# Optimization experiments

Hardware: AMD Instinct MI355X
Metric: run time of the kernel (lower is better)

The kernel has to match this reference:

```python
"""One inference step (DEPTH layers) of a hybrid causal decoder trunk, run on a prompt group and a sample group that share the same weights.

Layer (macaron, parallel gated mixers):
  x = x + 0.5 * SwiGLU_1(RMSNorm(x))
  h = RMSNorm(x);  z = h @ w_in  -> [GLU pair (2*CONV_CH) | q | k | v (12 heads x 64 each) | branch gates (2*D_MODEL)]
  A: Conformer convolution: GLU -> causal depthwise conv (width 31) -> LayerNorm over channels -> swish -> pointwise to D_MODEL
  B: dilated sliding-window attention (QK-norm, partial rotary on first 16 of 64 dims, theta 5e5), 3 head groups of 4 heads with
     (window, dilation) = (128,1), (512,4), (2048,16); query t reads t, t-d, ..., t-window (strided keys); head slot h of the
     three groups is combined with weights proportional to each group's softmax denominator -> 4 x 64 -> pointwise to D_MODEL
  x = x + w_out( sigmoid(g_A) * A + sigmoid(g_B) * B )
  x = x + 0.5 * SwiGLU_2(RMSNorm(x))

Inputs:
  x_prompt (BATCH, SEQ, D_MODEL), positions 0..SEQ-1
  x_sample (DEC_BATCH, DEC_SEQ, D_MODEL), positions PAST_LEN..PAST_LEN+DEC_SEQ-1
  cache_k_w{W}, cache_v_w{W}: (DEPTH, DEC_BATCH, min(W, PAST_LEN), 4, 64) keys (normed + rotated) / values of the last
      min(W, PAST_LEN) positions of head group with window W (contiguous per-sequence window buffers)
  state_conv: (DEPTH, DEC_BATCH, 30, CONV_CH) last 30 GLU outputs (depthwise conv inputs)
  weights with a leading DEPTH axis.
Output tuple:
  (y_prompt (BATCH, SEQ, D_MODEL), y_sample (DEC_BATCH, DEC_SEQ, D_MODEL),
   k_w128_p, v_w128_p, k_w512_p, v_w512_p, k_w2048_p, v_w2048_p : (DEPTH, BATCH, min(W, SEQ), 4, 64),
   conv_p : (DEPTH, BATCH, 30, CONV_CH),
   k_w128_s, v_w128_s, k_w512_s, v_w512_s, k_w2048_s, v_w2048_s : (DEPTH, DEC_BATCH, min(W, PAST_LEN + DEC_SEQ), 4, 64),
   conv_s : (DEPTH, DEC_BATCH, 30, CONV_CH))
"""
import functools
import jax, jax.numpy as jnp
from jax import lax

D_MODEL = 1024
BATCH = 4
SEQ = 4096
DEPTH = 1
DEC_BATCH = 128
DEC_SEQ = 4
PAST_LEN = 2048

HEAD_DIM = 64
WINDOWS = (128, 512, 2048)
DILATIONS = (1, 4, 16)
N_GROUPS = 3
HEADS_PER_GROUP = 4
N_HEADS = N_GROUPS * HEADS_PER_GROUP
ATTN_WIDTH = N_HEADS * HEAD_DIM
ATTN_OUT_WIDTH = HEADS_PER_GROUP * HEAD_DIM
ATTN_SCALE = HEAD_DIM ** -0.5
ROT_DIM = HEAD_DIM // 4
ROPE_THETA = 500000.0
CONV_CH = D_MODEL // 2
CONV_WIDTH = 31
D_FF = 256 * ((8 * D_MODEL // 3 + 255) // 256)
NORM_EPS = 1e-6
IN_SPLITS = (CONV_CH, 2 * CONV_CH, 2 * CONV_CH + ATTN_WIDTH, 2 * CONV_CH + 2 * ATTN_WIDTH, 2 * CONV_CH + 3 * ATTN_WIDTH)
IN_WIDTH = 2 * CONV_CH + 3 * ATTN_WIDTH + 2 * D_MODEL


def rmsnorm(x, g):
    xf = x.astype(jnp.float32)
    y = xf * lax.rsqrt(jnp.mean(xf * xf, axis=-1, keepdims=True) + NORM_EPS)
    return (y * g.astype(jnp.float32)).astype(x.dtype)


def swiglu_ffn(x, w_in, w_out):
    gate, up = jnp.split(x @ w_in, 2, axis=-1)
    return (jax.nn.silu(gate) * up) @ w_out


def rotary(x, pos):
    half = ROT_DIM // 2
    inv = jnp.float32(ROPE_THETA) ** (-jnp.arange(half, dtype=jnp.float32) * (2.0 / ROT_DIM))
    ang = pos.astype(jnp.float32)[:, None] * inv[None, :]
    cos = jnp.cos(ang)[:, None, :]
    sin = jnp.sin(ang)[:, None, :]
    xf = x.astype(jnp.float32)
    x1 = xf[..., :half]
    x2 = xf[..., half:ROT_DIM]
    out = jnp.concatenate([x1 * cos - x2 * sin, x2 * cos + x1 * sin, xf[..., ROT_DIM:]], axis=-1)
    return out.astype(x.dtype)


def mix_project(h, pos, w_in, b_gate, q_norm, k_norm):
    """Single combined input projection, partitioned among the conv channels, attention heads and branch gates."""
    u_a, u_b, q, k, v, gates = jnp.split(h @ w_in, list(IN_SPLITS), axis=-1)
    u = u_a * jax.nn.sigmoid(u_b)
    shp = h.shape[:-1] + (N_HEADS, HEAD_DIM)
    q = rotary(rmsnorm(q.reshape(shp), q_norm), pos)
    k = rotary(rmsnorm(k.reshape(shp), k_norm), pos)
    v = v.reshape(shp)
    gates = jax.nn.sigmoid((gates + b_gate).astype(jnp.float32)).astype(h.dtype)
    return u, q, k, v, gates


def conv_branch(conv_in, conv_w, conv_b, ln_g, ln_b, w_conv_out):
    y = lax.conv_general_dilated(conv_in, conv_w[:, None, :], window_strides=(1,), padding="VALID",
                                 dimension_numbers=("NWC", "WIO", "NWC"), feature_group_count=CONV_CH) + conv_b
    yf = y.astype(jnp.float32)
    mu = jnp.mean(yf, axis=-1, keepdims=True)
    var = jnp.mean(jnp.square(yf - mu), axis=-1, keepdims=True)
    yn = ((yf - mu) * lax.rsqrt(var + NORM_EPS) * ln_g.astype(jnp.float32) + ln_b.astype(jnp.float32)).astype(y.dtype)
    return jax.nn.silu(yn) @ w_conv_out


def _with_prev_block(xb):
    prev = jnp.concatenate([jnp.zeros_like(xb[:, :1]), xb[:, :-1]], axis=1)
    return jnp.concatenate([prev, xb], axis=2)


def _band_scores(q, k, window, dil):
    """Strided causal band scores. Position t = (n*blk + i)*dil + r; keys share residue r at subsampled distance 0..blk."""
    b, tp, h, e = q.shape
    blk = window // dil
    nb = tp // window
    qb = q.reshape(b, nb, blk, dil, h, e)
    kb = _with_prev_block(k.reshape(b, nb, blk, dil, h, e))
    s = jnp.einsum("bnidhe,bnjdhe->bnidhj", qb, kb).astype(jnp.float32) * ATTN_SCALE
    i = jnp.arange(blk)[:, None]
    j = jnp.arange(2 * blk)[None, :]
    n = jnp.arange(nb)[:, None, None]
    rel = i + blk - j
    valid = (rel >= 0) & (rel <= blk) & (n * blk + j - blk >= 0)
    s = jnp.where(valid[None, :, :, None, None, :], s, -jnp.inf)
    return s.reshape(b, tp, h, 2 * blk)


def _band_values(p, v, window, dil):
    b, tp, h, e = v.shape
    blk = window // dil
    nb = tp // window
    vb = _with_prev_block(v.reshape(b, nb, blk, dil, h, e))
    pb = p.reshape(b, nb, blk, dil, h, 2 * blk).astype(v.dtype)
    return jnp.einsum("bnidhj,bnjdhe->bnidhe", pb, vb).reshape(b, tp, h, e)


def dilated_attention_prompt(q, k, v):
    b, t = q.shape[:2]
    w_max = max(WINDOWS)
    tp = -(-t // w_max) * w_max
    pad = ((0, 0), (0, tp - t), (0, 0), (0, 0))
    q, k, v = jnp.pad(q, pad), jnp.pad(k, pad), jnp.pad(v, pad)
    groups = list(zip(WINDOWS, DILATIONS))
    scores = [_band_scores(q[:, :, g * HEADS_PER_GROUP:(g + 1) * HEADS_PER_GROUP],
                           k[:, :, g * HEADS_PER_GROUP:(g + 1) * HEADS_PER_GROUP], w, d)
              for g, (w, d) in enumerate(groups)]
    p = jax.nn.softmax(jnp.concatenate(scores, axis=-1), axis=-1)
    outs = []
    off = 0
    for g, (w, d) in enumerate(groups):
        nk = scores[g].shape[-1]
        outs.append(_band_values(p[..., off:off + nk], v[:, :, g * HEADS_PER_GROUP:(g + 1) * HEADS_PER_GROUP], w, d))
        off += nk
    out = functools.reduce(jnp.add, outs)
    return out[:, :t].reshape(b, t, ATTN_OUT_WIDTH)


def dilated_attention_sample(q, k_full, v_full):
    b, s_len = q.shape[:2]
    scores, vals = [], []
    for g, (w, d) in enumerate(zip(WINDOWS, DILATIONS)):
        kf, vf = k_full[g], v_full[g]
        past = kf.shape[1] - s_len
        nk = w // d + 1
        idx = past + jnp.arange(s_len)[:, None] - d * jnp.arange(nk)[None, :]
        valid = idx >= 0
        idxc = jnp.maximum(idx, 0)
        kg = jnp.take(kf, idxc, axis=1)
        vals.append(jnp.take(vf, idxc, axis=1))
        sc = jnp.einsum("bshe,bsjhe->bshj", q[:, :, g * HEADS_PER_GROUP:(g + 1) * HEADS_PER_GROUP], kg)
        sc = sc.astype(jnp.float32) * ATTN_SCALE
        scores.append(jnp.where(valid[None, :, None, :], sc, -jnp.inf))
    p = jax.nn.softmax(jnp.concatenate(scores, axis=-1), axis=-1)
    outs = []
    off = 0
    for g in range(N_GROUPS):
        nk = scores[g].shape[-1]
        outs.append(jnp.einsum("bshj,bsjhe->bshe", p[..., off:off + nk].astype(vals[g].dtype), vals[g]))
        off += nk
    out = functools.reduce(jnp.add, outs)
    return out.reshape(b, s_len, ATTN_OUT_WIDTH)


def merge_branches(a, b_attn, gates, w_attn_out, w_out):
    g_a, g_b = jnp.split(gates, 2, axis=-1)
    return (g_a * a + g_b * (b_attn @ w_attn_out)) @ w_out


def setup_inputs(seed: int = 0) -> dict:
    key = jax.random.key(seed)
    ks = iter(jax.random.split(key, 40))
    nrm = lambda shape, scale: scale * jax.random.normal(next(ks), shape, jnp.float32)
    gain = lambda shape: 1.0 + nrm(shape, 0.02)
    L = DEPTH
    lens = [min(w, PAST_LEN) for w in WINDOWS]
    cshape = lambda n: (L, DEC_BATCH, n, HEADS_PER_GROUP, HEAD_DIM)
    return {
        "x_prompt": nrm((BATCH, SEQ, D_MODEL), 1.0),
        "x_sample": nrm((DEC_BATCH, DEC_SEQ, D_MODEL), 1.0),
        "cache_k_w128": nrm(cshape(lens[0]), 1.0),
        "cache_v_w128": nrm(cshape(lens[0]), 1.0),
        "cache_k_w512": nrm(cshape(lens[1]), 1.0),
        "cache_v_w512": nrm(cshape(lens[1]), 1.0),
        "cache_k_w2048": nrm(cshape(lens[2]), 1.0),
        "cache_v_w2048": nrm(cshape(lens[2]), 1.0),
        "state_conv": nrm((L, DEC_BATCH, CONV_WIDTH - 1, CONV_CH), 0.5),
        "ffn1_norm": gain((L, D_MODEL)),
        "ffn1_w_in": nrm((L, D_MODEL, 2 * D_FF), D_MODEL ** -0.5),
        "ffn1_w_out": nrm((L, D_FF, D_MODEL), D_FF ** -0.5),
        "mix_norm": gain((L, D_MODEL)),
        "w_in": nrm((L, D_MODEL, IN_WIDTH), D_MODEL ** -0.5),
        "b_gate": nrm((L, 2 * D_MODEL), 0.02),
        "q_norm": gain((L, N_HEADS, HEAD_DIM)),
        "k_norm": gain((L, N_HEADS, HEAD_DIM)),
        "conv_w": nrm((L, CONV_WIDTH, CONV_CH), CONV_WIDTH ** -0.5),
        "conv_b": nrm((L, CONV_CH), 0.02),
        "conv_ln_g": gain((L, CONV_CH)),
        "conv_ln_b": nrm((L, CONV_CH), 0.02),
        "w_conv_out": nrm((L, CONV_CH, D_MODEL), CONV_CH ** -0.5),
        "w_attn_out": nrm((L, ATTN_OUT_WIDTH, D_MODEL), ATTN_OUT_WIDTH ** -0.5),
        "w_out": nrm((L, D_MODEL, D_MODEL), D_MODEL ** -0.5),
        "ffn2_norm": gain((L, D_MODEL)),
        "ffn2_w_in": nrm((L, D_MODEL, 2 * D_FF), D_MODEL ** -0.5),
        "ffn2_w_out": nrm((L, D_FF, D_MODEL), D_FF ** -0.5),
    }


def reference(x_prompt, x_sample, cache_k_w128, cache_v_w128, cache_k_w512, cache_v_w512, cache_k_w2048, cache_v_w2048,
              state_conv, ffn1_norm, ffn1_w_in, ffn1_w_out, mix_norm, w_in, b_gate, q_norm, k_norm, conv_w, conv_b,
              conv_ln_g, conv_ln_b, w_conv_out, w_attn_out, w_out, ffn2_norm, ffn2_w_in, ffn2_w_out):
    t = x_prompt.shape[1]
    s_len = x_sample.shape[1]
    pos_p = jnp.arange(t)
    pos_s = PAST_LEN + jnp.arange(s_len)
    cache_k = (cache_k_w128, cache_k_w512, cache_k_w2048)
    cache_v = (cache_v_w128, cache_v_w512, cache_v_w2048)
    new_k_p = [[] for _ in range(N_GROUPS)]
    new_v_p = [[] for _ in range(N_GROUPS)]
    new_k_s = [[] for _ in range(N_GROUPS)]
    new_v_s = [[] for _ in range(N_GROUPS)]
    new_conv_p, new_conv_s = [], []
    xp, xs = x_prompt, x_sample
    for l in range(DEPTH):
        xp = xp + 0.5 * swiglu_ffn(rmsnorm(xp, ffn1_norm[l]), ffn1_w_in[l], ffn1_w_out[l])
        xs = xs + 0.5 * swiglu_ffn(rmsnorm(xs, ffn1_norm[l]), ffn1_w_in[l], ffn1_w_out[l])
        hp = rmsnorm(xp, mix_norm[l])
        hs = rmsnorm(xs, mix_norm[l])
        up, qp, kp, vp, gp = mix_project(hp, pos_p, w_in[l], b_gate[l], q_norm[l], k_norm[l])
        us, qs, ks, vs, gs = mix_project(hs, pos_s, w_in[l], b_gate[l], q_norm[l], k_norm[l])
        conv_in_p = jnp.concatenate([jnp.zeros((up.shape[0], CONV_WIDTH - 1, CONV_CH), up.dtype), up], axis=1)
        conv_in_s = jnp.concatenate([state_conv[l].astype(us.dtype), us], axis=1)
        a_p = conv_branch(conv_in_p, conv_w[l], conv_b[l], conv_ln_g[l], conv_ln_b[l], w_conv_out[l])
        a_s = conv_branch(conv_in_s, conv_w[l], conv_b[l], conv_ln_g[l], conv_ln_b[l], w_conv_out[l])
        new_conv_p.append(conv_in_p[:, -(CONV_WIDTH - 1):])
        new_conv_s.append(conv_in_s[:, -(CONV_WIDTH - 1):])
        b_p = dilated_attention_prompt(qp, kp, vp)
        k_full, v_full = [], []
        for g, w in enumerate(WINDOWS):
            hsl = slice(g * HEADS_PER_GROUP, (g + 1) * HEADS_PER_GROUP)
            kf = jnp.concatenate([cache_k[g][l].astype(ks.dtype), ks[:, :, hsl]], axis=1)
            vf = jnp.concatenate([cache_v[g][l].astype(vs.dtype), vs[:, :, hsl]], axis=1)
            k_full.append(kf)
            v_full.append(vf)
            keep_p = min(w, t)
            keep_s = min(w, PAST_LEN + s_len)
            new_k_p[g].append(kp[:, t - keep_p:, hsl])
            new_v_p[g].append(vp[:, t - keep_p:, hsl])
            new_k_s[g].append(kf[:, kf.shape[1] - keep_s:])
            new_v_s[g].append(vf[:, vf.shape[1] - keep_s:])
        b_s = dilated_attention_sample(qs, k_full, v_full)
        xp = xp + merge_branches(a_p, b_p, gp, w_attn_out[l], w_out[l])
        xs = xs + merge_branches(a_s, b_s, gs, w_attn_out[l], w_out[l])
        xp = xp + 0.5 * swiglu_ffn(rmsnorm(xp, ffn2_norm[l]), ffn2_w_in[l], ffn2_w_out[l])
        xs = xs + 0.5 * swiglu_ffn(rmsnorm(xs, ffn2_norm[l]), ffn2_w_in[l], ffn2_w_out[l])
    return (xp, xs,
            jnp.stack(new_k_p[0]), jnp.stack(new_v_p[0]), jnp.stack(new_k_p[1]), jnp.stack(new_v_p[1]),
            jnp.stack(new_k_p[2]), jnp.stack(new_v_p[2]), jnp.stack(new_conv_p),
            jnp.stack(new_k_s[0]), jnp.stack(new_v_s[0]), jnp.stack(new_k_s[1]), jnp.stack(new_v_s[1]),
            jnp.stack(new_k_s[2]), jnp.stack(new_v_s[2]), jnp.stack(new_conv_s))
```

## Files before the change

### kernel.hip

```cpp
#include <hip/hip_runtime.h>
#include <cstdio>
#include <cstdint>
namespace pg8 {
#define PG8_LAS __attribute__((address_space(3)))
typedef unsigned short bf16_t;
typedef short bf16x8 __attribute__((ext_vector_type(8)));
typedef float f32x4 __attribute__((ext_vector_type(4)));
typedef unsigned u32x4 __attribute__((ext_vector_type(4)));
constexpr int BM = 256, BK = 64, HALF = 128, HTB = HALF * BK * 2  , STAGE_BYTES = 8 * HTB, NXCD = 8, WGM = 8;

__host__ __device__ __forceinline__ int lds_byte(int r, int c) { const int st = (r >> 4) * 2 + (c >> 5), rr = r & 15, cc = c & 31, ob = rr * 64 + cc * 2; return st * 1024 + (ob ^ (((ob >> 9) & 1) << 5)); }
__host__ __device__ __forceinline__ void stage_rc(int b, int& R, int& C) { const int st = b / 1024, sb = b % 1024, swz = sb ^ (((sb >> 9) & 1) << 5); R = (st >> 1) * 16 + swz / 64; C = (st & 1) * 32 + (swz % 64) / 2; }
__host__ __device__ __forceinline__ int perm32(int rho) { const int n = rho >> 4, i = rho & 15; return 8 * (i >> 2) + 4 * n + (i & 3); }

struct Unit { int pm, pn; };
struct Gemm { const bf16_t* A; const bf16_t* Bt; int M, N, K; };

struct StaticOrder {
    int nM, nN, nwg, G, c;
    __host__ __device__ void init(int M, int N, int G_, int c_) { nM = M / BM; nN = N / BM; nwg = nM * nN; G = G_; c = c_; }
    __host__ __device__ bool next(int i, Unit& u) const {
        const long L = (long)i * G + c; if (L >= nwg) return false;
        int wgid = (int)L; { const int q = nwg / NXCD, r = nwg % NXCD, xcd = wgid % NXCD, off = wgid / NXCD; wgid = (xcd < r ? xcd * (q + 1) : r * (q + 1) + (xcd - r) * q) + off; }
        const int nig = WGM * nN, gid = wgid / nig, fm = gid * WGM, gsz = (nM - fm) < WGM ? (nM - fm) : WGM;
        u.pm = fm + ((wgid % nig) % gsz); u.pn = (wgid % nig) / gsz; return true;
    }
    __device__ __forceinline__ void a_ready(const Unit&) const {}
    __device__ __forceinline__ void done(const Unit&) const {}
};

__device__ __forceinline__ unsigned cvt_pk_bf16(float lo, float hi) { unsigned r; asm volatile("v_cvt_pk_bf16_f32 %0, %1, %2" : "=v"(r) : "v"(lo), "v"(hi)); return r; }
typedef float f32x2 __attribute__((ext_vector_type(2)));
typedef unsigned u32x2 __attribute__((ext_vector_type(2)));
constexpr float NEPS = 1e-6f;
__device__ __forceinline__ float sigmoid_f(float x) { return __builtin_amdgcn_rcpf(1.f + __builtin_amdgcn_exp2f(-1.4426950408889634f * x)); }
__device__ __forceinline__ float silu_f(float x) { return x * sigmoid_f(x); }
__device__ __forceinline__ float bf2f(unsigned short h) { return __builtin_bit_cast(float, (unsigned)h << 16); }
__device__ __forceinline__ float bflo(unsigned w) { return __builtin_bit_cast(float, w << 16); }
__device__ __forceinline__ float bfhi(unsigned w) { return __builtin_bit_cast(float, w & 0xffff0000u); }

struct EpiSwiGLU {
    static constexpr bool PERM = false, AFTER_DRAIN = false;
    const float* rss; bf16_t* O;
    __device__ __forceinline__ void operator()(const f32x4 (&acc)[2][2][4][2], const Unit& u, int wr, int wc, int fr, int fq) const {
        const int row0 = u.pm * BM + wr * 64 + fr, col0 = u.pn * 128 + wc * 32 + 8 * fq;
#pragma unroll
        for (int ai = 0; ai < 2; ++ai)
#pragma unroll
            for (int m = 0; m < 4; ++m) {
                const int row = row0 + ai * HALF + m * 16;
                const float r = __builtin_amdgcn_rsqf(rss[row] * (1.f / 1024.f) + NEPS);
                float o[8];
#pragma unroll
                for (int n = 0; n < 2; ++n)
#pragma unroll
                    for (int e = 0; e < 4; ++e) o[4 * n + e] = silu_f(acc[ai][0][m][n][e] * r) * (acc[ai][1][m][n][e] * r);
                u32x4 w; w.x = cvt_pk_bf16(o[0], o[1]); w.y = cvt_pk_bf16(o[2], o[3]); w.z = cvt_pk_bf16(o[4], o[5]); w.w = cvt_pk_bf16(o[6], o[7]);
                *(u32x4*)(O + (size_t)row * 2816 + col0) = w;
            }
    }
};

template <bool NEXT> struct EpiResid {
    static constexpr bool PERM = false, AFTER_DRAIN = false;
    const float* base_p; const float* base_s; float* out; bf16_t* outb; float* rss; float alpha;
    __device__ __forceinline__ void operator()(const f32x4 (&acc)[2][2][4][2], const Unit& u, int wr, int wc, int fr, int fq) const {
        const int row0 = u.pm * BM + wr * 64 + fr, col0 = u.pn * BM + wc * 32 + 8 * fq;
        const float* base = (u.pm < 64) ? base_p : base_s;
#pragma unroll
        for (int ai = 0; ai < 2; ++ai)
#pragma unroll
            for (int m = 0; m < 4; ++m) {
                const int row = row0 + ai * HALF + m * 16; float ss = 0.f;
#pragma unroll
                for (int bj = 0; bj < 2; ++bj) {
                    const size_t off = (size_t)row * 1024 + col0 + bj * HALF;
                    const f32x4 b0 = *(const f32x4*)(base + off), b1 = *(const f32x4*)(base + off + 4);
                    const f32x4 v0 = b0 + acc[ai][bj][m][0] * alpha, v1 = b1 + acc[ai][bj][m][1] * alpha;
                    *(f32x4*)(out + off) = v0; *(f32x4*)(out + off + 4) = v1;
                    if (NEXT) {
                        u32x4 w; w.x = cvt_pk_bf16(v0[0], v0[1]); w.y = cvt_pk_bf16(v0[2], v0[3]); w.z = cvt_pk_bf16(v1[0], v1[1]); w.w = cvt_pk_bf16(v1[2], v1[3]);
                        *(u32x4*)(outb + off) = w;
                        ss += (v0[0] * v0[0] + v0[1] * v0[1]) + (v0[2] * v0[2] + v0[3] * v0[3]) + (v1[0] * v1[0] + v1[1] * v1[1]) + (v1[2] * v1[2] + v1[3] * v1[3]);
                    }
                }
                if (NEXT) { ss += __shfl_xor(ss, 16); ss += __shfl_xor(ss, 32); if (fq == 0) unsafeAtomicAdd(rss + row, ss); }
            }
    }
};

struct EpiGateA {
    static constexpr bool PERM = false, AFTER_DRAIN = false;
    const bf16_t* gates; float* tmp;
    __device__ __forceinline__ void operator()(const f32x4 (&acc)[2][2][4][2], const Unit& u, int wr, int wc, int fr, int fq) const {
        const int row0 = u.pm * BM + wr * 64 + fr, col0 = u.pn * BM + wc * 32 + 8 * fq;
#pragma unroll
        for (int ai = 0; ai < 2; ++ai)
#pragma unroll
            for (int m = 0; m < 4; ++m) {
                const int row = row0 + ai * HALF + m * 16;
#pragma unroll
                for (int bj = 0; bj < 2; ++bj) {
                    const int c = col0 + bj * HALF;
                    const u32x4 g = *(const u32x4*)(gates + (size_t)row * 2048 + c);
                    f32x4 v0 = acc[ai][bj][m][0], v1 = acc[ai][bj][m][1];
                    v0[0] *= bflo(g.x); v0[1] *= bfhi(g.x); v0[2] *= bflo(g.y); v0[3] *= bfhi(g.y);
                    v1[0] *= bflo(g.z); v1[1] *= bfhi(g.z); v1[2] *= bflo(g.w); v1[3] *= bfhi(g.w);
                    *(f32x4*)(tmp + (size_t)row * 1024 + c) = v0; *(f32x4*)(tmp + (size_t)row * 1024 + c + 4) = v1;
                }
            }
    }
};
struct EpiGateB {
    static constexpr bool PERM = false, AFTER_DRAIN = false;
    const bf16_t* gates; const float* tmp; bf16_t* mix;
    __device__ __forceinline__ void operator()(const f32x4 (&acc)[2][2][4][2], const Unit& u, int wr, int wc, int fr, int fq) const {
        const int row0 = u.pm * BM + wr * 64 + fr, col0 = u.pn * BM + wc * 32 + 8 * fq;
#pragma unroll
        for (int ai = 0; ai < 2; ++ai)
#pragma unroll
            for (int m = 0; m < 4; ++m) {
                const int row = row0 + ai * HALF + m * 16;
#pragma unroll
                for (int bj = 0; bj < 2; ++bj) {
                    const int c = col0 + bj * HALF;
                    const u32x4 g = *(const u32x4*)(gates + (size_t)row * 2048 + 1024 + c);
                    const f32x4 t0 = *(const f32x4*)(tmp + (size_t)row * 1024 + c), t1 = *(const f32x4*)(tmp + (size_t)row * 1024 + c + 4);
                    f32x4 v0 = acc[ai][bj][m][0], v1 = acc[ai][bj][m][1];
                    v0[0] = t0[0] + v0[0] * bflo(g.x); v0[1] = t0[1] + v0[1] * bfhi(g.x); v0[2] = t0[2] + v0[2] * bflo(g.y); v0[3] = t0[3] + v0[3] * bfhi(g.y);
                    v1[0] = t1[0] + v1[0] * bflo(g.z); v1[1] = t1[1] + v1[1] * bfhi(g.z); v1[2] = t1[2] + v1[2] * bflo(g.w); v1[3] = t1[3] + v1[3] * bfhi(g.w);
                    u32x4 w; w.x = cvt_pk_bf16(v0[0], v0[1]); w.y = cvt_pk_bf16(v0[2], v0[3]); w.z = cvt_pk_bf16(v1[0], v1[1]); w.w = cvt_pk_bf16(v1[2], v1[3]);
                    *(u32x4*)(mix + (size_t)row * 1024 + c) = w;
                }
            }
    }
};

struct EpiIn {
    static constexpr bool PERM = false, AFTER_DRAIN = false;
    const float* rss; bf16_t *U, *Q, *G; const float *b_gate, *qk_norm, *rot; float* out;
    static constexpr size_t O_KP0 = 17301504;
    __device__ __forceinline__ void operator()(const f32x4 (&acc)[2][2][4][2], const Unit& u, int wr, int wc, int fr, int fq) const {
        const int row0 = u.pm * BM + wr * 64 + fr; const int pn = u.pn; const bool samp = u.pm >= 64;
        if (pn < 4) {
            const int col0 = pn * 128 + wc * 32 + 8 * fq;
#pragma unroll
            for (int ai = 0; ai < 2; ++ai)
#pragma unroll
                for (int m = 0; m < 4; ++m) {
                    const int row = row0 + ai * HALF + m * 16; const float r = __builtin_amdgcn_rsqf(rss[row] * (1.f / 1024.f) + NEPS);
                    float o[8];
#pragma unroll
                    for (int n = 0; n < 2; ++n)
#pragma unroll
                        for (int e = 0; e < 4; ++e) o[4 * n + e] = (acc[ai][0][m][n][e] * r) * sigmoid_f(acc[ai][1][m][n][e] * r);
                    u32x4 w; w.x = cvt_pk_bf16(o[0], o[1]); w.y = cvt_pk_bf16(o[2], o[3]); w.z = cvt_pk_bf16(o[4], o[5]); w.w = cvt_pk_bf16(o[6], o[7]);
                    *(u32x4*)(U + (size_t)row * 512 + col0) = w;
                    float* cp = nullptr;
                    if (!samp) { const int t = row & 4095, b = row >> 12; if (t >= 4066) cp = out + 22806528 + ((size_t)(b * 30 + (t - 4066))) * 512 + col0; }
                    else { const int sr = row - 16384; cp = out + 199028736 + ((size_t)((sr >> 2) * 30 + 26 + (sr & 3))) * 512 + col0; }
                    if (cp) { *(f32x4*)cp = (f32x4){o[0], o[1], o[2], o[3]}; *(f32x4*)(cp + 4) = (f32x4){o[4], o[5], o[6], o[7]}; }
                }
        } else if (pn < 13) {
            const int kind = (pn - 4) / 3, g = (pn - 4) % 3;
            const int W = 128 << (2 * g);
            const int hcol = (4 * g + wc) * 64;
            int dim0[2][2];
#pragma unroll
            for (int n = 0; n < 2; ++n) { dim0[0][n] = (kind < 2 && fq < 2) ? 4 * fq + 8 * n : 8 * fq + 4 * n; dim0[1][n] = 32 + 8 * fq + 4 * n; }
            f32x4 gn[2][2];
            if (kind < 2) { const float* nw = qk_norm + kind * 768 + hcol;
#pragma unroll
                for (int bj = 0; bj < 2; ++bj)
#pragma unroll
                    for (int n = 0; n < 2; ++n) gn[bj][n] = *(const f32x4*)(nw + dim0[bj][n]); }
            bf16_t* dstb = Q + (size_t)kind * ((size_t)16896 * 768);
            size_t okp = 17301504, oks = 22867968;
            for (int gg = 0; gg < g; ++gg) { okp += (size_t)2 * 4 * (128 << (2 * gg)) * 256; oks += (size_t)2 * 128 * (128 << (2 * gg)) * 256; }
            if (kind == 2) { okp += (size_t)4 * W * 256; oks += (size_t)128 * W * 256; }
#pragma unroll
            for (int ai = 0; ai < 2; ++ai)
#pragma unroll
                for (int m = 0; m < 4; ++m) {
                    const int row = row0 + ai * HALF + m * 16; const float r = __builtin_amdgcn_rsqf(rss[row] * (1.f / 1024.f) + NEPS);
                    f32x4 v[2][2];
#pragma unroll
                    for (int bj = 0; bj < 2; ++bj)
#pragma unroll
                        for (int n = 0; n < 2; ++n) v[bj][n] = acc[ai][bj][m][n] * r;
                    int posidx, b, tt; float* cdst = nullptr;
                    if (!samp) { tt = row & 4095; b = row >> 12; posidx = tt; if (kind >= 1 && tt >= 4096 - W) cdst = out + okp + ((size_t)(b * W + (tt - (4096 - W))) * 4 + wc) * 64; }
                    else { const int sr = row - 16384; b = sr >> 2; tt = sr & 3; posidx = 4096 + tt; if (kind >= 1) cdst = out + oks + ((size_t)(b * W + (W - 4 + tt)) * 4 + wc) * 64; }
                    if (kind < 2) {
                        float ss = 0.f;
#pragma unroll
                        for (int bj = 0; bj < 2; ++bj)
#pragma unroll
                            for (int n = 0; n < 2; ++n) ss += (v[bj][n][0] * v[bj][n][0] + v[bj][n][1] * v[bj][n][1]) + (v[bj][n][2] * v[bj][n][2] + v[bj][n][3] * v[bj][n][3]);
                        ss += __shfl_xor(ss, 16); ss += __shfl_xor(ss, 32);
                        const float rn = __builtin_amdgcn_rsqf(ss * (1.f / 64.f) + NEPS);
#pragma unroll
                        for (int bj = 0; bj < 2; ++bj)
#pragma unroll
                            for (int n = 0; n < 2; ++n) v[bj][n] = v[bj][n] * rn * gn[bj][n];
                        if (fq < 2) {
                            const f32x4 cs = *(const f32x4*)(rot + (size_t)posidx * 16 + 4 * fq), sn = *(const f32x4*)(rot + (size_t)posidx * 16 + 8 + 4 * fq);
                            const f32x4 x1 = v[0][0], x2 = v[0][1];
                            v[0][0] = x1 * cs - x2 * sn; v[0][1] = x2 * cs + x1 * sn;
                        }
                        if (kind == 0) {
#pragma unroll
                            for (int bj = 0; bj < 2; ++bj)
#pragma unroll
                                for (int n = 0; n < 2; ++n) v[bj][n] = v[bj][n] * (0.125f * 1.4426950408889634f);
                        }
                    }
#pragma unroll
                    for (int bj = 0; bj < 2; ++bj)
#pragma unroll
                        for (int n = 0; n < 2; ++n) {
                            u32x2 w; w.x = cvt_pk_bf16(v[bj][n][0], v[bj][n][1]); w.y = cvt_pk_bf16(v[bj][n][2], v[bj][n][3]);
                            *(u32x2*)(dstb + (size_t)row * 768 + hcol + dim0[bj][n]) = w;
                            if (cdst) *(f32x4*)(cdst + dim0[bj][n]) = v[bj][n];
                        }
                }
        } else {
            const int col0 = (pn - 13) * 256 + wc * 32 + 8 * fq;
            f32x4 bv[2][2];
#pragma unroll
            for (int bj = 0; bj < 2; ++bj)
#pragma unroll
                for (int n = 0; n < 2; ++n) bv[bj][n] = *(const f32x4*)(b_gate + col0 + bj * HALF + 4 * n);
#pragma unroll
            for (int ai = 0; ai < 2; ++ai)
#pragma unroll
                for (int m = 0; m < 4; ++m) {
                    const int row = row0 + ai * HALF + m * 16; const float r = __builtin_amdgcn_rsqf(rss[row] * (1.f / 1024.f) + NEPS);
#pragma unroll
                    for (int bj = 0; bj < 2; ++bj) {
                        float o[8];
#pragma unroll
                        for (int n = 0; n < 2; ++n)
#pragma unroll
                            for (int e = 0; e < 4; ++e) o[4 * n + e] = sigmoid_f(acc[ai][bj][m][n][e] * r + bv[bj][n][e]);
                        u32x4 w; w.x = cvt_pk_bf16(o[0], o[1]); w.y = cvt_pk_bf16(o[2], o[3]); w.z = cvt_pk_bf16(o[4], o[5]); w.w = cvt_pk_bf16(o[6], o[7]);
                        *(u32x4*)(G + (size_t)row * 2048 + col0 + bj * HALF) = w;
                    }
                }
        }
    }
};
template <class Epi, class Sched, bool ALIGN_EPI = false, bool SP2 = false>
__device__ __forceinline__ void gemm_phase(PG8_LAS unsigned char* lds, const Gemm g, const Sched& S, const Epi& E) {
    const int tid = threadIdx.x, wid = __builtin_amdgcn_readfirstlane(tid >> 6), lane = tid & 63, wr = wid >> 2, wc = wid & 3, fr = lane & 15, fq = lane >> 4;
    const int K = g.K, nt = K / BK;
    unsigned voffA[2], voffB[2];
#pragma unroll
    for (int i = 0; i < 2; ++i) { int R, C; stage_rc(tid * 16 + i * 8192, R, C); const int Rb = Epi::PERM ? ((R & ~31) + perm32(R & 31)) : R;
        voffA[i] = (unsigned)(R * K + C) * 2u; voffB[i] = (unsigned)(Rb * K + C) * 2u; }
    const size_t kstep = (size_t)(BK * 2);
    const size_t hstep = (size_t)HALF * K * 2;
    const size_t tstep = 2 * hstep;
    const unsigned ldsw = (unsigned)wid * 1024u;
    const int aoff = lds_byte(wr * 64 + fr, fq * 8), boff = lds_byte(wc * 32 + fr, fq * 8);
#define PG8_SA(b, h) (((b) * 2 + (h)) * HTB)
#define PG8_SB(b, h) ((4 + (b) * 2 + (h)) * HTB)
#define PG8_STAGE(bufoff, gbase, voff) do { _Pragma("unroll") for (int _i = 0; _i < 2; ++_i) \
        __builtin_amdgcn_global_load_lds((const unsigned*)((const char*)(gbase) + (voff)[_i]), (PG8_LAS unsigned*)(lds + (bufoff) + ldsw + _i * 8192), 16, 0, 0); } while (0)
#define PG8_LDA(dst, b, h) do { _Pragma("unroll") for (int m = 0; m < 4; ++m) _Pragma("unroll") for (int k = 0; k < 2; ++k) dst[m][k] = *(const PG8_LAS bf16x8*)(lds + PG8_SA(b, h) + aoff + m * 2048 + k * 1024); } while (0)
#define PG8_LDB(dst, b, h) do { _Pragma("unroll") for (int n = 0; n < 2; ++n) _Pragma("unroll") for (int k = 0; k < 2; ++k) dst[n][k] = *(const PG8_LAS bf16x8*)(lds + PG8_SB(b, h) + boff + n * 2048 + k * 1024); } while (0)
#define PG8_MMA(ai, bj, At, Bt) do { __builtin_amdgcn_s_setprio(1); _Pragma("unroll") for (int m = 0; m < 4; ++m) _Pragma("unroll") for (int n = 0; n < 2; ++n) _Pragma("unroll") for (int k = 0; k < 2; ++k) \
        acc[ai][bj][m][n] = __builtin_amdgcn_mfma_f32_16x16x32_bf16(Bt[n][k], At[m][k], acc[ai][bj][m][n], 0, 0, 0); __builtin_amdgcn_s_setprio(0); } while (0)
#define PG8_WAIT_V(n) asm volatile("s_waitcnt vmcnt(" #n ")" ::: "memory")
#define PG8_WAIT_L(n) asm volatile("s_waitcnt lgkmcnt(" #n ")" ::: "memory")
#define PG8_BAR __builtin_amdgcn_s_barrier()
#define PG8_SCHED __builtin_amdgcn_sched_barrier(0)
    Unit cur, nxt; int ui = 0;
    if (!S.next(0, cur)) return;
    f32x4 acc[2][2][4][2];
#pragma unroll
    for (int a = 0; a < 2; ++a)
#pragma unroll
        for (int b = 0; b < 2; ++b)
#pragma unroll
            for (int m = 0; m < 4; ++m)
#pragma unroll
                for (int n = 0; n < 2; ++n) acc[a][b][m][n] = (f32x4){0.f, 0.f, 0.f, 0.f};
    bf16x8 At[4][2], B0[2][2], B1[2][2];
    const char* cA = (const char*)g.A + (size_t)cur.pm * tstep; const char* cB = (const char*)g.Bt + (size_t)cur.pn * tstep;
    S.a_ready(cur);
    if constexpr (SP2) {
        PG8_STAGE(PG8_SB(0, 0), cB, voffB); PG8_STAGE(PG8_SB(0, 1), cB + hstep, voffB); PG8_STAGE(PG8_SA(0, 0), cA, voffA); PG8_STAGE(PG8_SA(0, 1), cA + hstep, voffA);
        if (wr == 1) PG8_BAR;
        PG8_WAIT_V(2); PG8_BAR;
        PG8_STAGE(PG8_SB(1, 0), cB + kstep, voffB); PG8_STAGE(PG8_SA(1, 0), cA + kstep, voffA); PG8_STAGE(PG8_SB(1, 1), cB + hstep + kstep, voffB);
        PG8_WAIT_V(6); PG8_BAR;
    } else {
        PG8_STAGE(PG8_SB(0, 0), cB, voffB); PG8_STAGE(PG8_SA(0, 0), cA, voffA); PG8_STAGE(PG8_SB(0, 1), cB + hstep, voffB); PG8_STAGE(PG8_SA(0, 1), cA + hstep, voffA);
        if (wr == 1) PG8_BAR;
        PG8_WAIT_V(4); PG8_BAR;
        PG8_STAGE(PG8_SB(1, 0), cB + kstep, voffB); PG8_STAGE(PG8_SA(1, 0), cA + kstep, voffA); PG8_STAGE(PG8_SB(1, 1), cB + hstep + kstep, voffB);
        PG8_WAIT_V(6); PG8_BAR;
    }
    for (;;) {
        const bool has_next = S.next(ui + 1, nxt);
        const char* nA = has_next ? (const char*)g.A + (size_t)nxt.pm * tstep : cA; const char* nB = has_next ? (const char*)g.Bt + (size_t)nxt.pn * tstep : cB;
        for (int t = 0; t < nt; t += 2) {
            const bool last = (t == nt - 2);
            const char* a1 = cA + (size_t)(t + 1) * kstep;
            const char* a2 = last ? nA : cA + (size_t)(t + 2) * kstep; const char* b2 = last ? nB : cB + (size_t)(t + 2) * kstep;
            const char* a3 = a2 + kstep; const char* b3 = b2 + kstep;
            if (last && has_next) S.a_ready(nxt);
            if constexpr (SP2) {
            PG8_LDB(B0, 0, 0); PG8_LDB(B1, 0, 1); PG8_SCHED; PG8_LDA(At, 0, 0); PG8_STAGE(PG8_SA(1, 1), a1 + hstep, voffA);
            PG8_WAIT_V(8); PG8_WAIT_L(0); PG8_BAR; PG8_MMA(0, 0, At, B0); PG8_MMA(0, 1, At, B1); PG8_BAR; PG8_SCHED;
            PG8_LDA(At, 0, 1); PG8_STAGE(PG8_SB(0, 0), b2, voffB); PG8_STAGE(PG8_SB(0, 1), b2 + hstep, voffB); PG8_STAGE(PG8_SA(0, 0), a2, voffA);
            PG8_WAIT_V(8); PG8_WAIT_L(0); PG8_BAR; PG8_MMA(1, 0, At, B0); PG8_MMA(1, 1, At, B1); PG8_BAR; PG8_SCHED;
            PG8_LDB(B0, 1, 0); PG8_LDB(B1, 1, 1); PG8_SCHED; PG8_LDA(At, 1, 0); PG8_STAGE(PG8_SA(0, 1), a2 + hstep, voffA);
            PG8_WAIT_V(8); PG8_WAIT_L(0); PG8_BAR; PG8_MMA(0, 0, At, B0); PG8_MMA(0, 1, At, B1); PG8_BAR; PG8_SCHED;
            PG8_LDA(At, 1, 1); PG8_STAGE(PG8_SB(1, 0), b3, voffB); PG8_STAGE(PG8_SB(1, 1), b3 + hstep, voffB); PG8_STAGE(PG8_SA(1, 0), a3, voffA);
            PG8_WAIT_V(8); PG8_WAIT_L(0); PG8_BAR; PG8_MMA(1, 0, At, B0); PG8_MMA(1, 1, At, B1); PG8_BAR; PG8_SCHED;
            } else {
            PG8_LDB(B0, 0, 0); PG8_SCHED; PG8_LDA(At, 0, 0); PG8_STAGE(PG8_SA(1, 1), a1 + hstep, voffA);
            PG8_WAIT_L(8); PG8_BAR; PG8_WAIT_L(0); PG8_MMA(0, 0, At, B0); PG8_BAR; PG8_SCHED;
            PG8_LDB(B1, 0, 1); PG8_STAGE(PG8_SB(0, 0), b2, voffB);
            PG8_BAR; PG8_WAIT_L(0); PG8_MMA(0, 1, At, B1); PG8_BAR;
            PG8_LDA(At, 0, 1); PG8_STAGE(PG8_SA(0, 0), a2, voffA);
            PG8_BAR; PG8_WAIT_L(0); PG8_MMA(1, 0, At, B0); PG8_BAR; PG8_SCHED;
            PG8_STAGE(PG8_SB(0, 1), b2 + hstep, voffB);
            PG8_WAIT_V(6); PG8_BAR; PG8_MMA(1, 1, At, B1); PG8_BAR;
            PG8_LDB(B0, 1, 0); PG8_SCHED; PG8_LDA(At, 1, 0); PG8_STAGE(PG8_SA(0, 1), a2 + hstep, voffA);
            PG8_WAIT_L(8); PG8_BAR; PG8_WAIT_L(0); PG8_MMA(0, 0, At, B0); PG8_BAR; PG8_SCHED;
            PG8_LDB(B1, 1, 1); PG8_STAGE(PG8_SB(1, 0), b3, voffB);
            PG8_BAR; PG8_WAIT_L(0); PG8_MMA(0, 1, At, B1); PG8_BAR;
            PG8_LDA(At, 1, 1); PG8_STAGE(PG8_SA(1, 0), a3, voffA);
            PG8_BAR; PG8_WAIT_L(0); PG8_MMA(1, 0, At, B0); PG8_BAR; PG8_SCHED;
            PG8_STAGE(PG8_SB(1, 1), b3 + hstep, voffB);
            PG8_WAIT_V(6); PG8_BAR; PG8_MMA(1, 1, At, B1); PG8_BAR;
            }
        }
        if constexpr (ALIGN_EPI) { if (wr == 0) PG8_BAR; }
        if constexpr (!Epi::AFTER_DRAIN) { E(acc, cur, wr, wc, fr, fq); S.done(cur); }
        if (!has_next) break;
#pragma unroll
        for (int a = 0; a < 2; ++a)
#pragma unroll
            for (int b = 0; b < 2; ++b)
#pragma unroll
                for (int m = 0; m < 4; ++m)
#pragma unroll
                    for (int n = 0; n < 2; ++n) acc[a][b][m][n] = (f32x4){0.f, 0.f, 0.f, 0.f};
        cur = nxt; cA = nA; cB = nB; ++ui;
        if constexpr (ALIGN_EPI) { if (wr == 1) PG8_BAR; }
    }
    PG8_WAIT_V(0);
    if constexpr (!ALIGN_EPI) { if (wr == 0) PG8_BAR; }
    PG8_BAR;
    if constexpr (Epi::AFTER_DRAIN) { E.fused(acc, cur, wr, wc, fr, fq, lds, wid, lane); S.done(cur); }
#undef PG8_SA
#undef PG8_SB
#undef PG8_STAGE
#undef PG8_LDA
#undef PG8_LDB
#undef PG8_MMA
#undef PG8_WAIT_V
#undef PG8_WAIT_L
#undef PG8_BAR
#undef PG8_SCHED
}
}

#ifndef MK_N_LAUNCHES
#define MK_N_LAUNCHES 1
#endif
constexpr int N_PHASES = 10;
constexpr int TP = 16384, TS = 512, T = TP + TS, D = 1024, FF = 2816, NIN = 5376;
#define GAS __attribute__((address_space(1)))
#define LAS __attribute__((address_space(3)))
typedef unsigned short bf16;
typedef float f32x4 __attribute__((ext_vector_type(4)));
typedef float f32x16 __attribute__((ext_vector_type(16)));
typedef short bf16x8 __attribute__((ext_vector_type(8)));
typedef unsigned v4u __attribute__((ext_vector_type(4)));
typedef unsigned v2u __attribute__((ext_vector_type(2)));

constexpr size_t al256(size_t x) { return (x + 255) & ~(size_t)255; }
constexpr size_t WS_BAR = 0, WS_CTL = 16384, WS_BAR_BYTES = 32768;
constexpr size_t WS_RSS0 = WS_BAR_BYTES, WS_RSS1 = WS_RSS0 + al256((size_t)T * 4), WS_RSS2 = WS_RSS1 + al256((size_t)T * 4);
constexpr size_t WS_ROT = WS_RSS2 + al256((size_t)T * 4);
constexpr size_t WS_QKN = WS_ROT + al256((size_t)4100 * 16 * 4);
constexpr size_t WS_W1 = WS_QKN + al256((size_t)1536 * 4);
constexpr size_t WS_W2 = WS_W1 + (size_t)2 * FF * D * 2;
constexpr size_t WS_W3 = WS_W2 + (size_t)D * FF * 2;
constexpr size_t WS_W4A = WS_W3 + (size_t)NIN * D * 2;
constexpr size_t WS_W4B = WS_W4A + (size_t)D * 512 * 2;
constexpr size_t WS_W5 = WS_W4B + (size_t)D * 256 * 2;
constexpr size_t WS_W6 = WS_W5 + (size_t)D * D * 2;
constexpr size_t WS_W7 = WS_W6 + (size_t)2 * FF * D * 2;
constexpr size_t WS_XB = WS_W7 + (size_t)D * FF * 2;
constexpr size_t WS_ACT = WS_XB + (size_t)T * D * 2;
constexpr size_t WS_X1 = WS_ACT + (size_t)T * FF * 2;
constexpr size_t WS_X1B = WS_X1 + (size_t)T * D * 4;
constexpr size_t WS_U = WS_X1B + (size_t)T * D * 2;
constexpr size_t WS_Q = WS_U + (size_t)T * 512 * 2;
constexpr size_t WS_K = WS_Q + (size_t)T * 768 * 2;
constexpr size_t WS_V = WS_K + (size_t)T * 768 * 2;
constexpr size_t WS_G = WS_V + (size_t)T * 768 * 2;
constexpr size_t WS_CONVF = WS_G + (size_t)T * 2048 * 2;
constexpr size_t WS_OG = WS_CONVF + (size_t)T * 512 * 2;
constexpr size_t WS_ML = WS_OG + (size_t)3 * T * 256 * 2;
constexpr size_t WS_BATT = WS_ML + (size_t)3 * T * 8 * 4;
constexpr size_t WS_TMP = WS_BATT + (size_t)T * 256 * 2;
constexpr size_t WS_MIX = WS_TMP + (size_t)T * D * 4;
constexpr size_t WS_X2 = WS_MIX + (size_t)T * D * 2;
constexpr size_t WS_X2B = WS_X2 + (size_t)T * D * 4;
constexpr size_t WS_END = WS_X2B + (size_t)T * D * 2;

constexpr size_t O_CP = 22806528, O_KS0 = 22867968, O_CS = 199028736;

constexpr int LDS_BYTES = 131072 + 1024;

__device__ __forceinline__ unsigned f2bf(float f) { unsigned u = __builtin_bit_cast(unsigned, f); return (u + 0x7fffu + ((u >> 16) & 1u)) >> 16; }
__device__ __forceinline__ unsigned pk2(float lo, float hi) { return f2bf(lo) | (f2bf(hi) << 16); }
__device__ __forceinline__ float bf2f_g(unsigned short h) { return __builtin_bit_cast(float, (unsigned)h << 16); }
__device__ __forceinline__ float bfl(unsigned w) { return __builtin_bit_cast(float, w << 16); }
__device__ __forceinline__ float bfh(unsigned w) { return __builtin_bit_cast(float, w & 0xffff0000u); }
__device__ __forceinline__ float wave_sum(float v) {
#pragma unroll
    for (int o = 1; o < 64; o <<= 1) v += __shfl_xor(v, o);
    return v;
}

struct Args { const float* in[27]; float* out; unsigned char* ws; int ph_lo, ph_hi; };

__device__ __forceinline__ int perm32(int rho) { const int n = rho >> 4, i = rho & 15; return 8 * (i >> 2) + 4 * n + (i & 3); }
template <int MAP> __device__ __forceinline__ int src_col(int nd) {
    if (MAP == 0) return (nd & ~31) + perm32(nd & 31);
    const int pn = nd >> 8, w = nd & 255, bj = w >> 7, rem = w & 127, wc = rem >> 5, slot = rem & 31;
    if (MAP == 1) return bj * FF + pn * 128 + wc * 32 + perm32(slot);
    if (pn < 4) return bj * 512 + pn * 128 + wc * 32 + perm32(slot);
    if (pn < 13) {
        int dim;
        if (pn < 10 && bj == 0) { const int fq = (slot & 15) >> 2, n = slot >> 4, e = slot & 3; dim = fq < 2 ? 4 * fq + 8 * n + e : 8 * fq + 4 * n + e; }
        else dim = 32 * bj + perm32(slot);
        return 1024 + (pn - 4) * 256 + wc * 64 + dim;
    }
    return 3328 + (pn - 13) * 256 + bj * 128 + wc * 32 + perm32(slot);
}
template <int MAP> __device__ __forceinline__ void p0_transpose_item(const float* W, int K, int Ns, int Nd, bf16* WT, const float* gain, LAS float* scr, int item, int lane) {
    const int nblk = Nd / 32, kb = item / nblk, nb = item % nblk, k0 = 64 * kb, n0 = 32 * nb;
    const int sc = src_col<MAP>(n0 + (lane & 31));
#pragma unroll 8
    for (int i = 0; i < 32; ++i) { const int kk = 2 * i + (lane >> 5); float v = W[(size_t)(k0 + kk) * Ns + sc]; if (gain) v *= gain[k0 + kk]; scr[kk * 33 + (lane & 31)] = v; }
    asm volatile("s_waitcnt lgkmcnt(0)" ::: "memory");
    const int c = lane & 7;
#pragma unroll
    for (int j = 0; j < 4; ++j) { const int n = (lane >> 3) + 8 * j; const LAS float* s = scr + (8 * c) * 33 + n;
        v4u o; o.x = pk2(s[0 * 33], s[1 * 33]); o.y = pk2(s[2 * 33], s[3 * 33]); o.z = pk2(s[4 * 33], s[5 * 33]); o.w = pk2(s[6 * 33], s[7 * 33]);
        *(v4u*)(WT + (size_t)(n0 + n) * K + k0 + 8 * c) = o; }
    asm volatile("s_waitcnt lgkmcnt(0)" ::: "memory");
}
constexpr int N_CHUNKS = 10752 + 128;
__device__ __forceinline__ void copy_chunk(const Args& a, int id, int tid) {
    const float* src; float* dst; int nrows;
    if (id < 10752) {
        int g, r;
        if (id < 512) { g = 0; r = id; } else if (id < 2560) { g = 1; r = id - 512; } else { g = 2; r = id - 2560; }
        const int W = 128 << (2 * g), cpb = 2 << (2 * g);
        const int kv = r / (128 * cpb), r2 = r % (128 * cpb), b = r2 / cpb, ch = r2 % cpb, row0 = ch * 64;
        nrows = (W - 4 - row0) < 64 ? (W - 4 - row0) : 64;
        size_t oks = O_KS0; for (int gg = 0; gg < g; ++gg) oks += (size_t)2 * 128 * (128 << (2 * gg)) * 256;
        oks += (size_t)kv * 128 * W * 256;
        src = a.in[2 + 2 * g + kv] + ((size_t)b * W + 4 + row0) * 256; dst = a.out + oks + ((size_t)b * W + row0) * 256;
    } else { const int b = id - 10752; src = a.in[8] + ((size_t)b * 30 + 4) * 512; dst = a.out + O_CS + (size_t)b * 30 * 512; nrows = 52; }
    const int n4 = nrows * 64; const f32x4* s4 = (const f32x4*)src; f32x4* d4 = (f32x4*)dst;
    f32x4 v[8];
#pragma unroll
    for (int k = 0; k < 8; ++k) { const int i = tid + 512 * k; if (i < n4) v[k] = __builtin_nontemporal_load(s4 + i); }
#pragma unroll
    for (int k = 0; k < 8; ++k) { const int i = tid + 512 * k; if (i < n4) __builtin_nontemporal_store(v[k], d4 + i); }
}
__device__ __forceinline__ void filler(const Args& a, unsigned* ctl, int phase, unsigned my_units, unsigned total_units, volatile LAS unsigned* misc, int tid) {
    unsigned* done = ctl + 64 * (1 + phase);
    if (tid == 0 && total_units) __hip_atomic_fetch_add(done, my_units, __ATOMIC_RELAXED, __HIP_MEMORY_SCOPE_AGENT);
    for (int it = 0;; ++it) {
        if (tid == 0) { unsigned id = N_CHUNKS;
            if (!total_units || __hip_atomic_load(done, __ATOMIC_RELAXED, __HIP_MEMORY_SCOPE_AGENT) < total_units) id = __hip_atomic_fetch_add(ctl, 1u, __ATOMIC_RELAXED, __HIP_MEMORY_SCOPE_AGENT);
            misc[16 + (it & 1)] = id; }
        __syncthreads();
        const unsigned id = misc[16 + (it & 1)];
        if (id >= (unsigned)N_CHUNKS) break;
        copy_chunk(a, (int)id, tid);
    }
}
__device__ __forceinline__ unsigned units_of(int nwg, int G, int c) { return c < nwg ? (unsigned)((nwg - c + G - 1) / G) : 0u; }

__device__ __forceinline__ void p0_prologue(const Args& a, LAS unsigned char* lds, int G, int bid, int tid) {
    const int wave = tid >> 6, lane = tid & 63;
    LAS float* scr = (LAS float*)(lds + wave * 16384);
    const int gw = bid * 8 + wave, NGW = G * 8;
    unsigned char* ws = a.ws;
    constexpr int I_IN = (D / 64) * (2 * FF / 32), I_OUT = (FF / 64) * (D / 32), I_3 = (D / 64) * (NIN / 32), I_4A = (512 / 64) * (D / 32), I_4B = (256 / 64) * (D / 32), I_5 = (D / 64) * (D / 32);
    constexpr int NITEMS = 2 * I_IN + 2 * I_OUT + I_3 + I_4A + I_4B + I_5;
    for (int it = gw; it < NITEMS; it += NGW) {
        int r = it;
        if (r < I_IN) { p0_transpose_item<1>(a.in[10], D, 2 * FF, 2 * FF, (bf16*)(ws + WS_W1), a.in[9], scr, r, lane); continue; } r -= I_IN;
        if (r < I_IN) { p0_transpose_item<1>(a.in[25], D, 2 * FF, 2 * FF, (bf16*)(ws + WS_W6), a.in[24], scr, r, lane); continue; } r -= I_IN;
        if (r < I_OUT) { p0_transpose_item<0>(a.in[11], FF, D, D, (bf16*)(ws + WS_W2), nullptr, scr, r, lane); continue; } r -= I_OUT;
        if (r < I_OUT) { p0_transpose_item<0>(a.in[26], FF, D, D, (bf16*)(ws + WS_W7), nullptr, scr, r, lane); continue; } r -= I_OUT;
        if (r < I_3) { p0_transpose_item<2>(a.in[13], D, NIN, NIN, (bf16*)(ws + WS_W3), a.in[12], scr, r, lane); continue; } r -= I_3;
        if (r < I_4A) { p0_transpose_item<0>(a.in[21], 512, D, D, (bf16*)(ws + WS_W4A), nullptr, scr, r, lane); continue; } r -= I_4A;
        if (r < I_4B) { p0_transpose_item<0>(a.in[22], 256, D, D, (bf16*)(ws + WS_W4B), nullptr, scr, r, lane); continue; } r -= I_4B;
        p0_transpose_item<0>(a.in[23], D, D, D, (bf16*)(ws + WS_W5), nullptr, scr, r, lane);
    }
    float* rss0 = (float*)(ws + WS_RSS0); float* rss1 = (float*)(ws + WS_RSS1); float* rss2 = (float*)(ws + WS_RSS2);
    bf16* XB = (bf16*)(ws + WS_XB);
    for (int m = gw; m < T; m += NGW) {
        const float* xr = (m < TP) ? a.in[0] + (size_t)m * D : a.in[1] + (size_t)(m - TP) * D;
        const f32x4* x4 = (const f32x4*)xr + lane; f32x4 v[4]; float s = 0.f;
#pragma unroll
        for (int j = 0; j < 4; ++j) { v[j] = x4[64 * j]; s += (v[j][0] * v[j][0] + v[j][1] * v[j][1]) + (v[j][2] * v[j][2] + v[j][3] * v[j][3]); }
        s = wave_sum(s);
        if (lane == 0) { rss0[m] = s; rss1[m] = 0.f; rss2[m] = 0.f; }
        v2u* o8 = (v2u*)(XB + (size_t)m * D) + lane;
#pragma unroll
        for (int j = 0; j < 4; ++j) { v2u w; w.x = pk2(v[j][0], v[j][1]); w.y = pk2(v[j][2], v[j][3]); o8[64 * j] = w; }
    }
    const size_t gtid = (size_t)bid * 512 + tid, nthr = (size_t)G * 512;
    float* rot = (float*)(ws + WS_ROT);
    for (size_t i = gtid; i < (size_t)4100 * 8; i += nthr) {
        const int p = (int)(i >> 3), f = (int)(i & 7); const int pos = p < 4096 ? p : 2048 + (p - 4096);
        const double inv = exp2(-(double)f * (18.931568569324174 / 8.0));
        const double rev = (double)pos * inv * 0.15915494309189535;
        const double fr = rev - rint(rev);
        const float ang = (float)(fr * 6.283185307179586);
        rot[(size_t)p * 16 + f] = __builtin_amdgcn_cosf((float)fr); rot[(size_t)p * 16 + 8 + f] = __builtin_amdgcn_sinf((float)fr); (void)ang;
    }
    { float* qkn = (float*)(ws + WS_QKN); for (size_t i = gtid; i < 1536; i += nthr) qkn[i] = i < 768 ? a.in[15][i] : a.in[16][i - 768]; }
}

__device__ __forceinline__ int crow(int r, int hi) { return (r & 3) + 8 * (r >> 2) + 4 * hi; }
constexpr int KS_STRIDE = 144, VT_OFF = 384 * KS_STRIDE, VT_STRIDE = 776;
__device__ __forceinline__ void attn_prompt_unit(LAS unsigned char* lds, const bf16* Q, const bf16* Kb, const bf16* Vb, bf16* OG, float* ML, int unit, int tid) {
    const int b = unit / 192; int rem = unit % 192; const int g = rem / 64; rem %= 64; const int h = rem / 16, x = rem % 16;
    const int dsh = 2 * g, d = 1 << dsh, nblk = 16 >> dsh, r = x / nblk, qb = x % nblk, i0 = qb * 256;
    const int hc = (4 * g + h) * 64;
    __syncthreads();
    if (tid < 384) {
        const int s = tid, i = i0 - 128 + s;
        v4u kv[8], vv[8];
        if (i >= 0) { const size_t row = (size_t)b * 4096 + (size_t)i * d + r; const v4u* kp = (const v4u*)(Kb + row * 768 + hc); const v4u* vp = (const v4u*)(Vb + row * 768 + hc);
#pragma unroll
            for (int j = 0; j < 8; ++j) { kv[j] = kp[j]; vv[j] = vp[j]; } }
        else {
#pragma unroll
            for (int j = 0; j < 8; ++j) { kv[j] = (v4u){0u, 0u, 0u, 0u}; vv[j] = (v4u){0u, 0u, 0u, 0u}; } }
#pragma unroll
        for (int j = 0; j < 8; ++j) *(LAS v4u*)(lds + s * KS_STRIDE + 16 * j) = kv[j];
#pragma unroll
        for (int j = 0; j < 8; ++j)
#pragma unroll
            for (int e = 0; e < 4; ++e) { const unsigned w = vv[j][e];
                *(LAS unsigned short*)(lds + VT_OFF + (8 * j + 2 * e) * VT_STRIDE + s * 2) = (unsigned short)(w & 0xffffu);
                *(LAS unsigned short*)(lds + VT_OFF + (8 * j + 2 * e + 1) * VT_STRIDE + s * 2) = (unsigned short)(w >> 16); }
    }
    __syncthreads();
    const int w = tid >> 6, lane = tid & 63, ql = lane & 31, hi = lane >> 5;
    const int iq = i0 + 32 * w + ql; const size_t qrow = (size_t)b * 4096 + (size_t)iq * d + r;
    bf16x8 qf[4];
#pragma unroll
    for (int kk = 0; kk < 4; ++kk) qf[kk] = *(const bf16x8*)(Q + qrow * 768 + hc + 16 * kk + 8 * hi);
    f32x16 S[5];
#pragma unroll
    for (int j = 0; j < 5; ++j) {
#pragma unroll
        for (int e = 0; e < 16; ++e) S[j][e] = 0.f;
#pragma unroll
        for (int kk = 0; kk < 4; ++kk) { const bf16x8 af = *(const LAS bf16x8*)(lds + (32 * (w + j) + ql) * KS_STRIDE + (16 * kk + 8 * hi) * 2);
            S[j] = __builtin_amdgcn_mfma_f32_32x32x16_bf16(af, qf[kk], S[j], 0, 0, 0); }
    }
    float mx = -INFINITY;
#pragma unroll
    for (int j = 0; j < 5; ++j)
#pragma unroll
        for (int e = 0; e < 16; ++e) { const int kl = crow(e, hi); const int rel = 128 + ql - 32 * j - kl; const int ik = i0 - 128 + 32 * (w + j) + kl;
            const bool valid = (rel >= 0) && (rel <= 128) && (ik >= 0);
            S[j][e] = valid ? S[j][e] : -INFINITY; mx = fmaxf(mx, S[j][e]); }
    mx = fmaxf(mx, __shfl_xor(mx, 32));
    float l = 0.f;
#pragma unroll
    for (int j = 0; j < 5; ++j)
#pragma unroll
        for (int e = 0; e < 16; ++e) { const float p = __builtin_amdgcn_exp2f(S[j][e] - mx); S[j][e] = p; l += p; }
    l += __shfl_xor(l, 32);
    f32x16 O[2];
#pragma unroll
    for (int e = 0; e < 16; ++e) { O[0][e] = 0.f; O[1][e] = 0.f; }
#pragma unroll
    for (int j = 0; j < 5; ++j)
#pragma unroll
        for (int c = 0; c < 2; ++c) {
            v4u pw; pw.x = pk2(S[j][8 * c + 0], S[j][8 * c + 1]); pw.y = pk2(S[j][8 * c + 2], S[j][8 * c + 3]); pw.z = pk2(S[j][8 * c + 4], S[j][8 * c + 5]); pw.w = pk2(S[j][8 * c + 6], S[j][8 * c + 7]);
            const bf16x8 pf = __builtin_bit_cast(bf16x8, pw);
            const int s0 = 32 * (w + j) + 16 * c + 4 * hi;
#pragma unroll
            for (int dt = 0; dt < 2; ++dt) { const int dim = 32 * dt + ql;
                const v2u lo = *(const LAS v2u*)(lds + VT_OFF + dim * VT_STRIDE + s0 * 2), hh = *(const LAS v2u*)(lds + VT_OFF + dim * VT_STRIDE + (s0 + 8) * 2);
                v4u vw; vw.x = lo.x; vw.y = lo.y; vw.z = hh.x; vw.w = hh.y;
                O[dt] = __builtin_amdgcn_mfma_f32_32x32x16_bf16(__builtin_bit_cast(bf16x8, vw), pf, O[dt], 0, 0, 0); }
        }
    const float inv = 1.f / l;
    bf16* og = OG + ((size_t)g * T + qrow) * 256 + h * 64;
#pragma unroll
    for (int dt = 0; dt < 2; ++dt)
#pragma unroll
        for (int q4 = 0; q4 < 4; ++q4) { v2u w2; w2.x = pk2(O[dt][4 * q4] * inv, O[dt][4 * q4 + 1] * inv); w2.y = pk2(O[dt][4 * q4 + 2] * inv, O[dt][4 * q4 + 3] * inv);
            *(v2u*)(og + 32 * dt + 8 * q4 + 4 * hi) = w2; }
    if (hi == 0) { float* ml = ML + (((size_t)g * T + qrow) * 4 + h) * 2; ml[0] = mx; ml[1] = l; }
}

__device__ __forceinline__ void attn_sample_task(const Args& a, const bf16* Q, const bf16* Kb, const bf16* Vb, bf16* OG, float* ML, int task, int lane) {
    const int b = task / 12, g = (task % 12) >> 2, s = task & 3;
    const int W = 128 << (2 * g), d = 1 << (2 * g);
    const float* ck = a.in[2 + 2 * g] + (size_t)b * W * 256 + lane * 4; const float* cv = a.in[3 + 2 * g] + (size_t)b * W * 256 + lane * 4;
    const size_t row = (size_t)TP + b * 4 + s; const int head = lane >> 4, dl = (lane & 15) * 4;
    const int hcol = (4 * g + head) * 64 + dl;
    float q[4]; { const v2u qw = *(const v2u*)(Q + row * 768 + hcol); q[0] = bfl(qw.x); q[1] = bfh(qw.x); q[2] = bfl(qw.y); q[3] = bfh(qw.y); }
    float m = -INFINITY, l = 0.f, o[4] = {0.f, 0.f, 0.f, 0.f};
#pragma unroll 1
    for (int j0 = 0; j0 < 136; j0 += 8) {
        f32x4 kk[8], vv[8];
#pragma unroll
        for (int jj = 0; jj < 8; ++jj) { const int j = j0 + jj; int idx = W + s - d * j; if (j > 128) idx = 0;
            if (idx >= W) { const size_t r2 = (size_t)TP + b * 4 + (idx - W); const v2u kw = *(const v2u*)(Kb + r2 * 768 + hcol), vw = *(const v2u*)(Vb + r2 * 768 + hcol);
                kk[jj] = (f32x4){bfl(kw.x), bfh(kw.x), bfl(kw.y), bfh(kw.y)}; vv[jj] = (f32x4){bfl(vw.x), bfh(vw.x), bfl(vw.y), bfh(vw.y)}; }
            else { kk[jj] = *(const f32x4*)(ck + (size_t)idx * 256); vv[jj] = *(const f32x4*)(cv + (size_t)idx * 256); } }
        float sc[8]; float cm = -INFINITY;
#pragma unroll
        for (int jj = 0; jj < 8; ++jj) { float t = (kk[jj][0] * q[0] + kk[jj][1] * q[1]) + (kk[jj][2] * q[2] + kk[jj][3] * q[3]);
            t += __shfl_xor(t, 1); t += __shfl_xor(t, 2); t += __shfl_xor(t, 4); t += __shfl_xor(t, 8);
            sc[jj] = (j0 + jj <= 128) ? t : -INFINITY; cm = fmaxf(cm, sc[jj]); }
        const float mn = fmaxf(m, cm), scale = __builtin_amdgcn_exp2f(m - mn);
        l *= scale; o[0] *= scale; o[1] *= scale; o[2] *= scale; o[3] *= scale;
#pragma unroll
        for (int jj = 0; jj < 8; ++jj) { const float p = __builtin_amdgcn_exp2f(sc[jj] - mn); l += p; o[0] += p * vv[jj][0]; o[1] += p * vv[jj][1]; o[2] += p * vv[jj][2]; o[3] += p * vv[jj][3]; }
        m = mn;
    }
    const float inv = 1.f / l;
    v2u w2; w2.x = pk2(o[0] * inv, o[1] * inv); w2.y = pk2(o[2] * inv, o[3] * inv);
    *(v2u*)(OG + ((size_t)g * T + row) * 256 + head * 64 + dl) = w2;
    if ((lane & 15) == 0) { float* ml = ML + (((size_t)g * T + row) * 4 + head) * 2; ml[0] = m; ml[1] = l; }
}

template <int NTOK, bool SAMPLE> __device__ __forceinline__ void conv_unit(const Args& a, LAS unsigned char* lds, const bf16* U, bf16* CONVF, const float (&cw)[31], int unit, int tid) {
    const int c = tid; float win[NTOK + 30];
    size_t row0;
    if (!SAMPLE) { row0 = (size_t)unit * NTOK; const int t0 = (int)(row0 & 4095);
#pragma unroll
        for (int jr = 0; jr < NTOK + 30; ++jr) { const int t = t0 - 30 + jr; win[jr] = (t >= 0) ? bf2f_g(U[(row0 - 30 + jr) * 512 + c]) : 0.f; } }
    else { row0 = (size_t)TP + (size_t)unit * 4; const float* st = a.in[8] + (size_t)unit * 30 * 512 + c;
#pragma unroll
        for (int jr = 0; jr < 30; ++jr) win[jr] = st[jr * 512];
#pragma unroll
        for (int jr = 0; jr < NTOK; ++jr) win[30 + jr] = bf2f_g(U[(row0 + jr) * 512 + c]); }
    const float cb = a.in[18][c];
    LAS float* yb = (LAS float*)lds;
    __syncthreads();
#pragma unroll
    for (int t = 0; t < NTOK; ++t) { float y = cb;
#pragma unroll
        for (int j = 0; j < 31; ++j) y += cw[j] * win[t + j];
        yb[t * 512 + c] = y; }
    __syncthreads();
    const int w = tid >> 6, lane = tid & 63;
    constexpr int TPW = (NTOK + 7) / 8;
#pragma unroll
    for (int tt = 0; tt < TPW; ++tt) { const int t = w * TPW + tt;
        if (t < NTOK) {
            float y[8]; float s = 0.f;
#pragma unroll
            for (int i = 0; i < 8; ++i) { y[i] = yb[t * 512 + lane + 64 * i]; s += y[i]; }
            const float mu = wave_sum(s) * (1.f / 512.f); float q = 0.f;
#pragma unroll
            for (int i = 0; i < 8; ++i) { y[i] -= mu; q += y[i] * y[i]; }
            const float rstd = __builtin_amdgcn_rsqf(wave_sum(q) * (1.f / 512.f) + 1e-6f);
#pragma unroll
            for (int i = 0; i < 8; ++i) { const int cc = lane + 64 * i; const float z = y[i] * rstd * a.in[19][cc] + a.in[20][cc];
                const float sw = z * __builtin_amdgcn_rcpf(1.f + __builtin_amdgcn_exp2f(-1.4426950408889634f * z));
                CONVF[(row0 + t) * 512 + cc] = (bf16)f2bf(sw); }
        }
    }
}

__device__ __forceinline__ void combine_groups(const bf16* OG, const float* ML, bf16* BATT, size_t gtid, size_t nthr) {
    for (size_t i = gtid; i < (size_t)T * 32; i += nthr) {
        const size_t row = i >> 5; const int c8 = (int)(i & 31), h = c8 >> 3;
        float mg[3], lg[3]; v4u og[3];
#pragma unroll
        for (int g = 0; g < 3; ++g) { const float* ml = ML + (((size_t)g * T + row) * 4 + h) * 2; mg[g] = ml[0]; lg[g] = ml[1]; og[g] = *(const v4u*)(OG + ((size_t)g * T + row) * 256 + c8 * 8); }
        const float M = fmaxf(mg[0], fmaxf(mg[1], mg[2]));
        float wg[3], ws = 0.f;
#pragma unroll
        for (int g = 0; g < 3; ++g) { wg[g] = __builtin_amdgcn_exp2f(mg[g] - M) * lg[g]; ws += wg[g]; }
        const float inv = 1.f / ws; float o[8];
#pragma unroll
        for (int e = 0; e < 8; ++e) o[e] = 0.f;
#pragma unroll
        for (int g = 0; g < 3; ++g) { const float wn = wg[g] * inv;
#pragma unroll
            for (int e = 0; e < 4; ++e) { o[2 * e] += wn * bfl(og[g][e]); o[2 * e + 1] += wn * bfh(og[g][e]); } }
        v4u w; w.x = pk2(o[0], o[1]); w.y = pk2(o[2], o[3]); w.z = pk2(o[4], o[5]); w.w = pk2(o[6], o[7]);
        *(v4u*)(BATT + row * 256 + c8 * 8) = w;
    }
}

#define XB_TMO      128
#define XB_XCNT(j)  (256  + 64 * (j))
#define XB_XSUB(j)  (1280 + 64 * (j))
#define XB_XGEN(j)  (2304 + 64 * (j))
#define XB_TOP      3328
#define XB_TOPGEN   3392
#define XCD_BAR_WORDS 3456
#define XB_SPIN_CAP (1u << 18)

__device__ __forceinline__ unsigned xb_ld(unsigned* p)              { return __hip_atomic_load(p, __ATOMIC_RELAXED, __HIP_MEMORY_SCOPE_AGENT); }
__device__ __forceinline__ unsigned xb_add(unsigned* p, unsigned v) { return __hip_atomic_fetch_add(p, v, __ATOMIC_RELAXED, __HIP_MEMORY_SCOPE_AGENT); }
__device__ __forceinline__ unsigned xb_xcc_id() { return (unsigned)__builtin_amdgcn_s_getreg((3 << 11) | 20) & 0xFu; }
#define XB_SPIN(cond, bar) do { unsigned _sp = 0; while (cond) { __builtin_amdgcn_s_sleep(1); \
    if ((++_sp & 255u) == 0u) { if (xb_ld(&(bar)[XB_TMO])) break; if (_sp > XB_SPIN_CAP) { atomicAdd(&(bar)[XB_TMO], 1u); break; } } } } while (0)

struct XcdBarrier {
    unsigned* bar; unsigned x;
    volatile LAS unsigned* st;
};

__device__ __forceinline__ XcdBarrier xcd_barrier_post(unsigned* bar, volatile LAS unsigned* st) {
    XcdBarrier b; b.bar = bar; b.x = xb_xcc_id(); b.st = st;
    if (threadIdx.x == 0) (void)xb_add(&bar[XB_XCNT(b.x)], 1u);
    return b;
}
__device__ __forceinline__ void xcd_barrier_complete(unsigned* bar, unsigned x, unsigned& nloc, unsigned& nx) {
    const unsigned G = gridDim.x * gridDim.y * gridDim.z;
    unsigned sum, cnt, mine, sp = 0u;
    for (;;) {
        sum = 0u; cnt = 0u; mine = 0u;
#pragma unroll
        for (unsigned j = 0; j < 16; ++j) { const unsigned c = xb_ld(&bar[XB_XCNT(j)]); sum += c; cnt += (c > 0u) ? 1u : 0u; mine = (j == x) ? c : mine; }
        if (sum == G) break;
        __builtin_amdgcn_s_sleep(1);
        if ((++sp & 255u) == 0u) { if (xb_ld(&bar[XB_TMO])) break; if (sp > XB_SPIN_CAP) { atomicAdd(&bar[XB_TMO], 1u); break; } }
    }
    nloc = mine > 0u ? mine : 1u; nx = cnt > 0u ? cnt : 1u;
}

__device__ __forceinline__ void xcd_barrier(const XcdBarrier& b) {
    asm volatile("s_waitcnt vmcnt(0)" ::: "memory");
    __syncthreads();
    if (threadIdx.x == 0) {
        unsigned* bar = b.bar;
        __builtin_amdgcn_s_waitcnt(0);
        unsigned nloc = b.st[0], nx = b.st[1];
        if (nloc == 0u) { xcd_barrier_complete(bar, b.x, nloc, nx); b.st[0] = nloc; b.st[1] = nx; }
        const unsigned old = xb_add(&bar[XB_XSUB(b.x)], 1u);
        const unsigned gen = old / nloc;
        if (old + 1u == (gen + 1u) * nloc) {
            __builtin_amdgcn_fence(__ATOMIC_RELEASE, "agent");
            asm volatile("s_waitcnt vmcnt(0)" ::: "memory");
            const unsigned og = xb_add(&bar[XB_TOP], 1u);
            const unsigned tg = og / nx;
            if (og + 1u == (tg + 1u) * nx) xb_add(&bar[XB_TOPGEN], 1u);
            else XB_SPIN(xb_ld(&bar[XB_TOPGEN]) == tg, bar);
            __builtin_amdgcn_fence(__ATOMIC_ACQUIRE, "agent");
            xb_add(&bar[XB_XGEN(b.x)], 1u);
            asm volatile("s_waitcnt vmcnt(0)" ::: "memory");
        } else {
            XB_SPIN(xb_ld(&bar[XB_XGEN(b.x)]) == gen, bar);
            __builtin_amdgcn_fence(__ATOMIC_ACQUIRE, "agent");
            asm volatile("s_waitcnt vmcnt(0)" ::: "memory");
        }
    }
    __syncthreads();
}
__global__ void __launch_bounds__(512, 2) mk_fwd(Args args) {
    extern __shared__ __attribute__((aligned(16))) unsigned char lds_raw[];
    LAS unsigned char* lds = (LAS unsigned char*)lds_raw;
    const int tid = threadIdx.x, G = gridDim.x, bid = blockIdx.x;
    unsigned char* ws = args.ws;
    const int lo = args.ph_lo, hi = args.ph_hi;
#define IN(k) (lo <= (k) && (k) < hi)
#define SEAM(k) do { if (IN(k) && IN((k) + 1)) { xcd_barrier(bar); } } while (0)
    volatile LAS unsigned* MISC = (volatile LAS unsigned*)(lds + 131072);
    if (tid < 64) MISC[tid] = 0u;
    __syncthreads();
    unsigned* fctl = (unsigned*)(ws + WS_CTL);
    XcdBarrier bar; bar.bar = (unsigned*)(ws + WS_BAR); bar.x = 0; bar.st = nullptr;
    if (hi - lo > 1) bar = xcd_barrier_post((unsigned*)(ws + WS_BAR), MISC + 8);
    float* rss0 = (float*)(ws + WS_RSS0); float* rss1 = (float*)(ws + WS_RSS1); float* rss2 = (float*)(ws + WS_RSS2);
    bf16* XB = (bf16*)(ws + WS_XB); bf16* ACT = (bf16*)(ws + WS_ACT); float* X1 = (float*)(ws + WS_X1); bf16* X1B = (bf16*)(ws + WS_X1B);
    bf16* Ub = (bf16*)(ws + WS_U); bf16* Qb = (bf16*)(ws + WS_Q); bf16* Kb = (bf16*)(ws + WS_K); bf16* Vb = (bf16*)(ws + WS_V); bf16* Gb = (bf16*)(ws + WS_G);
    bf16* CONVF = (bf16*)(ws + WS_CONVF); bf16* OG = (bf16*)(ws + WS_OG); float* ML = (float*)(ws + WS_ML); bf16* BATT = (bf16*)(ws + WS_BATT);
    float* TMP = (float*)(ws + WS_TMP); bf16* MIX = (bf16*)(ws + WS_MIX); float* X2 = (float*)(ws + WS_X2); bf16* X2B = (bf16*)(ws + WS_X2B);

    if (IN(0)) { p0_prologue(args, lds, G, bid, tid); }
    SEAM(0);
    if (IN(1)) {
        pg8::Gemm g{XB, (const bf16*)(ws + WS_W1), T, 2 * FF, D}; pg8::StaticOrder S; S.init(T, 2 * FF, G, bid);
        pg8::EpiSwiGLU E{rss0, ACT};
        pg8::gemm_phase<pg8::EpiSwiGLU, pg8::StaticOrder, true, true>(lds, g, S, E);
        filler(args, fctl, 1, units_of((T / 256) * (2 * FF / 256), G, bid), (unsigned)((T / 256) * (2 * FF / 256)), MISC, tid);
    }
    SEAM(1);
    if (IN(2)) {
        pg8::Gemm g{ACT, (const bf16*)(ws + WS_W2), T, D, FF}; pg8::StaticOrder S; S.init(T, D, G, bid);
        pg8::EpiResid<true> E{args.in[0], args.in[1] - (size_t)TP * D, X1, X1B, rss1, 0.5f};
        pg8::gemm_phase<pg8::EpiResid<true>, pg8::StaticOrder, true, true>(lds, g, S, E);
        filler(args, fctl, 2, units_of((T / 256) * 4, G, bid), (unsigned)((T / 256) * 4), MISC, tid);
    }
    SEAM(2);
    if (IN(3)) {
        pg8::Gemm g{X1B, (const bf16*)(ws + WS_W3), T, NIN, D}; pg8::StaticOrder S; S.init(T, NIN, G, bid);
        pg8::EpiIn E{rss1, Ub, Qb, Gb, args.in[14], (const float*)(ws + WS_QKN), (const float*)(ws + WS_ROT), args.out};
        pg8::gemm_phase<pg8::EpiIn, pg8::StaticOrder, true, true>(lds, g, S, E);
        filler(args, fctl, 3, units_of((T / 256) * (NIN / 256), G, bid), (unsigned)((T / 256) * (NIN / 256)), MISC, tid);
    }
    SEAM(3);
    if (IN(4)) {
        for (int u = bid; u < 768; u += G) attn_prompt_unit(lds, Qb, Kb, Vb, OG, ML, u, tid);
        for (int u = bid; u < 192; u += G) attn_sample_task(args, Qb, Kb, Vb, OG, ML, u * 8 + (tid >> 6), tid & 63);
        float cw[31];
#pragma unroll
        for (int j = 0; j < 31; ++j) cw[j] = args.in[17][j * 512 + tid];
        for (int u = bid; u < 1024; u += G) conv_unit<16, false>(args, lds, Ub, CONVF, cw, u, tid);
        for (int u = bid; u < 128; u += G) conv_unit<4, true>(args, lds, Ub, CONVF, cw, u, tid);
    }
    SEAM(4);
    if (IN(5)) {
        combine_groups(OG, ML, BATT, (size_t)bid * 512 + tid, (size_t)G * 512);
        __syncthreads();
        pg8::Gemm g{CONVF, (const bf16*)(ws + WS_W4A), T, D, 512}; pg8::StaticOrder S; S.init(T, D, G, bid);
        pg8::EpiGateA E{Gb, TMP};
        pg8::gemm_phase<pg8::EpiGateA, pg8::StaticOrder, true, true>(lds, g, S, E);
        filler(args, fctl, 5, units_of((T / 256) * 4, G, bid), (unsigned)((T / 256) * 4), MISC, tid);
    }
    SEAM(5);
    if (IN(6)) {
        pg8::Gemm g{BATT, (const bf16*)(ws + WS_W4B), T, D, 256}; pg8::StaticOrder S; S.init(T, D, G, bid);
        pg8::EpiGateB E{Gb, TMP, MIX};
        pg8::gemm_phase<pg8::EpiGateB, pg8::StaticOrder, true, true>(lds, g, S, E);
        filler(args, fctl, 6, units_of((T / 256) * 4, G, bid), (unsigned)((T / 256) * 4), MISC, tid);
    }
    SEAM(6);
    if (IN(7)) {
        pg8::Gemm g{MIX, (const bf16*)(ws + WS_W5), T, D, D}; pg8::StaticOrder S; S.init(T, D, G, bid);
        pg8::EpiResid<true> E{X1, X1, X2, X2B, rss2, 1.0f};
        pg8::gemm_phase<pg8::EpiResid<true>, pg8::StaticOrder, true, true>(lds, g, S, E);
        filler(args, fctl, 7, units_of((T / 256) * 4, G, bid), (unsigned)((T / 256) * 4), MISC, tid);
    }
    SEAM(7);
    if (IN(8)) {
        pg8::Gemm g{X2B, (const bf16*)(ws + WS_W6), T, 2 * FF, D}; pg8::StaticOrder S; S.init(T, 2 * FF, G, bid);
        pg8::EpiSwiGLU E{rss2, ACT};
        pg8::gemm_phase<pg8::EpiSwiGLU, pg8::StaticOrder, true, true>(lds, g, S, E);
        filler(args, fctl, 8, units_of((T / 256) * (2 * FF / 256), G, bid), (unsigned)((T / 256) * (2 * FF / 256)), MISC, tid);
    }
    SEAM(8);
    if (IN(9)) {
        pg8::Gemm g{ACT, (const bf16*)(ws + WS_W7), T, D, FF}; pg8::StaticOrder S; S.init(T, D, G, bid);
        pg8::EpiResid<false> E{X2, X2, args.out, nullptr, nullptr, 0.5f};
        pg8::gemm_phase<pg8::EpiResid<false>, pg8::StaticOrder, true, true>(lds, g, S, E);
        filler(args, fctl, 9, units_of((T / 256) * 4, G, bid), 0u, MISC, tid);
    }
#undef IN
#undef SEAM
}

extern "C" void kernel_launch(void* const* d_in, const int* in_sizes, int n_in, void* d_out, int out_size, void* d_ws, size_t ws_size, hipStream_t stream) {
    static int grid = 0;
    if (grid == 0) {
        int dev = 0, cus = 0, per_cu = 0;
        if (n_in != 27 || ws_size < WS_END) { fprintf(stderr, "kernel_launch: unexpected n_in %d / ws %zu (need %zu)\n", n_in, ws_size, (size_t)WS_END); grid = -1; return; }
        (void)hipGetDevice(&dev);
        (void)hipDeviceGetAttribute(&cus, hipDeviceAttributeMultiprocessorCount, dev);
        if (hipFuncSetAttribute((const void*)mk_fwd, hipFuncAttributeMaxDynamicSharedMemorySize, LDS_BYTES) != hipSuccess) { fprintf(stderr, "kernel_launch: hipFuncSetAttribute failed\n"); grid = -1; return; }
        if (hipOccupancyMaxActiveBlocksPerMultiprocessor(&per_cu, (const void*)mk_fwd, 512, LDS_BYTES) != hipSuccess || per_cu < 1) { fprintf(stderr, "kernel_launch: occupancy query failed (%d)\n", per_cu); per_cu = 1; }
        (void)hipGetLastError();
        grid = cus;
        fprintf(stderr, "kernel_launch: cus %d per_cu %d grid %d\n", cus, per_cu, grid);
    }
    if (grid < 0) return;
    Args a{};
    for (int i = 0; i < 27; ++i) a.in[i] = (const float*)d_in[i];
    a.out = (float*)d_out; a.ws = (unsigned char*)d_ws;
#if MK_N_LAUNCHES == 1
    a.ph_lo = 0; a.ph_hi = N_PHASES;
    if (hipMemsetAsync((char*)d_ws + WS_BAR, 0, WS_BAR_BYTES, stream) != hipSuccess) { fprintf(stderr, "kernel_launch: memset failed\n"); return; }
    hipLaunchKernelGGL(mk_fwd, dim3(grid), dim3(512), LDS_BYTES, stream, a);
#else
    for (int p = 0; p < N_PHASES; ++p) { a.ph_lo = p; a.ph_hi = p + 1; hipLaunchKernelGGL(mk_fwd, dim3(grid), dim3(512), LDS_BYTES, stream, a); }
#endif
}
```

Before: 1.534 ms.

## Split sample-row GEMMs into staggered sub-phases and prefetch attention tiles dynamically

Restructures the persistent megakernel from 10 to 12 phases. The sample rows' GEMM tiles are split off through a new SubOrder scheduler and run on a few workgroups alongside the next phase's prompt GEMM, so the small sample work overlaps the big prompt work. Prompt attention and conv units now come from a dynamic atomic work queue, and the next unit's K/V loads are prefetched while the current unit computes. Causal masking is simplified, cache copy chunks are made larger with a restructured filler loop, and nontemporal loads are used in the prologue and the weight transpose. The cost is more complex cross-phase dependencies and extra atomics, which raise the risk of races or load imbalance.

```diff
diff --git a/kernel.hip b/kernel.hip
--- a/kernel.hip
+++ b/kernel.hip
@@ -32,6 +32,18 @@
 __device__ __forceinline__ unsigned cvt_pk_bf16(float lo, float hi) { unsigned r; asm volatile("v_cvt_pk_bf16_f32 %0, %1, %2" : "=v"(r) : "v"(lo), "v"(hi)); return r; }
 typedef float f32x2 __attribute__((ext_vector_type(2)));
 typedef unsigned u32x2 __attribute__((ext_vector_type(2)));
+struct SubOrder {
+    int nM, nN, nwg, G, c, pm_off;
+    __host__ __device__ void init(int nM_, int nN_, int pm_off_, int G_, int c_) { nM = nM_; nN = nN_; nwg = (c_ >= 0 && c_ < G_) ? nM * nN : 0; G = G_; c = c_; pm_off = pm_off_; }
+    __host__ __device__ bool next(int i, Unit& u) const {
+        const long L = (long)i * G + c; if (c < 0 || L >= nwg) return false;
+        int wgid = (int)L; { const int q = nwg / NXCD, r = nwg % NXCD, xcd = wgid % NXCD, off = wgid / NXCD; wgid = (xcd < r ? xcd * (q + 1) : r * (q + 1) + (xcd - r) * q) + off; }
+        const int nig = WGM * nN, gid = wgid / nig, fm = gid * WGM, gsz = (nM - fm) < WGM ? (nM - fm) : WGM;
+        u.pm = pm_off + fm + ((wgid % nig) % gsz); u.pn = (wgid % nig) / gsz; return true;
+    }
+    __device__ __forceinline__ void a_ready(const Unit&) const {}
+    __device__ __forceinline__ void done(const Unit&) const {}
+};
 constexpr float NEPS = 1e-6f;
 __device__ __forceinline__ float sigmoid_f(float x) { return __builtin_amdgcn_rcpf(1.f + __builtin_amdgcn_exp2f(-1.4426950408889634f * x)); }
 __device__ __forceinline__ float silu_f(float x) { return x * sigmoid_f(x); }
@@ -252,7 +264,8 @@
 };
 template <class Epi, class Sched, bool ALIGN_EPI = false, bool SP2 = false>
 __device__ __forceinline__ void gemm_phase(PG8_LAS unsigned char* lds, const Gemm g, const Sched& S, const Epi& E) {
-    const int tid = threadIdx.x, wid = __builtin_amdgcn_readfirstlane(tid >> 6), lane = tid & 63, wr = wid >> 2, wc = wid & 3, fr = lane & 15, fq = lane >> 4;
+    int tid_o = threadIdx.x; asm volatile("" : "+v"(tid_o));
+    const int tid = tid_o, wid = __builtin_amdgcn_readfirstlane(tid >> 6), lane = tid & 63, wr = wid >> 2, wc = wid & 3, fr = lane & 15, fq = lane >> 4;
     const int K = g.K, nt = K / BK;
     unsigned voffA[2], voffB[2];
 #pragma unroll
@@ -373,7 +386,7 @@
 #ifndef MK_N_LAUNCHES
 #define MK_N_LAUNCHES 1
 #endif
-constexpr int N_PHASES = 10;
+constexpr int N_PHASES = 12;
 constexpr int TP = 16384, TS = 512, T = TP + TS, D = 1024, FF = 2816, NIN = 5376;
 #define GAS __attribute__((address_space(1)))
 #define LAS __attribute__((address_space(3)))
@@ -450,8 +463,14 @@
 template <int MAP> __device__ __forceinline__ void p0_transpose_item(const float* W, int K, int Ns, int Nd, bf16* WT, const float* gain, LAS float* scr, int item, int lane) {
     const int nblk = Nd / 32, kb = item / nblk, nb = item % nblk, k0 = 64 * kb, n0 = 32 * nb;
     const int sc = src_col<MAP>(n0 + (lane & 31));
-#pragma unroll 8
-    for (int i = 0; i < 32; ++i) { const int kk = 2 * i + (lane >> 5); float v = W[(size_t)(k0 + kk) * Ns + sc]; if (gain) v *= gain[k0 + kk]; scr[kk * 33 + (lane & 31)] = v; }
+    float tv[32];
+#pragma unroll
+    for (int i = 0; i < 32; ++i) { const int kk = 2 * i + (lane >> 5); tv[i] = __builtin_nontemporal_load(W + (size_t)(k0 + kk) * Ns + sc); }
+    if (gain) {
+#pragma unroll
+        for (int i = 0; i < 32; ++i) tv[i] *= gain[k0 + 2 * i + (lane >> 5)]; }
+#pragma unroll
+    for (int i = 0; i < 32; ++i) scr[(2 * i + (lane >> 5)) * 33 + (lane & 31)] = tv[i];
     asm volatile("s_waitcnt lgkmcnt(0)" ::: "memory");
     const int c = lane & 7;
 #pragma unroll
@@ -460,40 +479,49 @@
         *(v4u*)(WT + (size_t)(n0 + n) * K + k0 + 8 * c) = o; }
     asm volatile("s_waitcnt lgkmcnt(0)" ::: "memory");
 }
-constexpr int N_CHUNKS = 10752 + 128;
+constexpr int N_CHUNKS = 5376 + 128;
 __device__ __forceinline__ void copy_chunk(const Args& a, int id, int tid) {
     const float* src; float* dst; int nrows;
-    if (id < 10752) {
+    if (id < 5376) {
         int g, r;
-        if (id < 512) { g = 0; r = id; } else if (id < 2560) { g = 1; r = id - 512; } else { g = 2; r = id - 2560; }
-        const int W = 128 << (2 * g), cpb = 2 << (2 * g);
-        const int kv = r / (128 * cpb), r2 = r % (128 * cpb), b = r2 / cpb, ch = r2 % cpb, row0 = ch * 64;
-        nrows = (W - 4 - row0) < 64 ? (W - 4 - row0) : 64;
+        if (id < 256) { g = 0; r = id; } else if (id < 1280) { g = 1; r = id - 256; } else { g = 2; r = id - 1280; }
+        const int W = 128 << (2 * g), cpb = 1 << (2 * g);
+        const int kv = r / (128 * cpb), r2 = r % (128 * cpb), b = r2 / cpb, ch = r2 % cpb, row0 = ch * 128;
+        nrows = (W - 4 - row0) < 128 ? (W - 4 - row0) : 128;
         size_t oks = O_KS0; for (int gg = 0; gg < g; ++gg) oks += (size_t)2 * 128 * (128 << (2 * gg)) * 256;
         oks += (size_t)kv * 128 * W * 256;
         src = a.in[2 + 2 * g + kv] + ((size_t)b * W + 4 + row0) * 256; dst = a.out + oks + ((size_t)b * W + row0) * 256;
-    } else { const int b = id - 10752; src = a.in[8] + ((size_t)b * 30 + 4) * 512; dst = a.out + O_CS + (size_t)b * 30 * 512; nrows = 52; }
+    } else { const int b = id - 5376; src = a.in[8] + ((size_t)b * 30 + 4) * 512; dst = a.out + O_CS + (size_t)b * 30 * 512; nrows = 52; }
     const int n4 = nrows * 64; const f32x4* s4 = (const f32x4*)src; f32x4* d4 = (f32x4*)dst;
-    f32x4 v[8];
-#pragma unroll
-    for (int k = 0; k < 8; ++k) { const int i = tid + 512 * k; if (i < n4) v[k] = __builtin_nontemporal_load(s4 + i); }
-#pragma unroll
-    for (int k = 0; k < 8; ++k) { const int i = tid + 512 * k; if (i < n4) __builtin_nontemporal_store(v[k], d4 + i); }
+    f32x4 v[16];
+#pragma unroll
+    for (int k = 0; k < 16; ++k) { const int i = tid + 512 * k; if (i < n4) v[k] = __builtin_nontemporal_load(s4 + i); }
+#pragma unroll
+    for (int k = 0; k < 16; ++k) { const int i = tid + 512 * k; if (i < n4) __builtin_nontemporal_store(v[k], d4 + i); }
 }
 __device__ __forceinline__ void filler(const Args& a, unsigned* ctl, int phase, unsigned my_units, unsigned total_units, volatile LAS unsigned* misc, int tid) {
     unsigned* done = ctl + 64 * (1 + phase);
-    if (tid == 0 && total_units) __hip_atomic_fetch_add(done, my_units, __ATOMIC_RELAXED, __HIP_MEMORY_SCOPE_AGENT);
-    for (int it = 0;; ++it) {
-        if (tid == 0) { unsigned id = N_CHUNKS;
-            if (!total_units || __hip_atomic_load(done, __ATOMIC_RELAXED, __HIP_MEMORY_SCOPE_AGENT) < total_units) id = __hip_atomic_fetch_add(ctl, 1u, __ATOMIC_RELAXED, __HIP_MEMORY_SCOPE_AGENT);
-            misc[16 + (it & 1)] = id; }
+    if (tid == 0) { if (total_units) __hip_atomic_fetch_add(done, my_units, __ATOMIC_RELAXED, __HIP_MEMORY_SCOPE_AGENT);
+        unsigned id = N_CHUNKS;
+        if (!total_units || __hip_atomic_load(done, __ATOMIC_RELAXED, __HIP_MEMORY_SCOPE_AGENT) < total_units) id = __hip_atomic_fetch_add(ctl, 1u, __ATOMIC_RELAXED, __HIP_MEMORY_SCOPE_AGENT);
+        misc[16] = id; }
+    __syncthreads();
+    unsigned id = misc[16];
+    for (int it = 1; id < (unsigned)N_CHUNKS; ++it) {
+        unsigned nxt = N_CHUNKS;
+        if (tid == 0) { if (!total_units || __hip_atomic_load(done, __ATOMIC_RELAXED, __HIP_MEMORY_SCOPE_AGENT) < total_units) nxt = __hip_atomic_fetch_add(ctl, 1u, __ATOMIC_RELAXED, __HIP_MEMORY_SCOPE_AGENT); }
+        copy_chunk(a, (int)id, tid);
+        if (tid == 0) misc[16 + (it & 1)] = nxt;
         __syncthreads();
-        const unsigned id = misc[16 + (it & 1)];
-        if (id >= (unsigned)N_CHUNKS) break;
-        copy_chunk(a, (int)id, tid);
-    }
-}
-__device__ __forceinline__ unsigned units_of(int nwg, int G, int c) { return c < nwg ? (unsigned)((nwg - c + G - 1) / G) : 0u; }
+        id = misc[16 + (it & 1)];
+    }
+}
+__device__ __forceinline__ unsigned grab(unsigned* ctr, volatile LAS unsigned* misc, int& it, int tid) {
+    if (tid == 0) misc[20 + (it & 1)] = __hip_atomic_fetch_add(ctr, 1u, __ATOMIC_RELAXED, __HIP_MEMORY_SCOPE_AGENT);
+    __syncthreads();
+    const unsigned v = (unsigned)__builtin_amdgcn_readfirstlane((int)misc[20 + (it & 1)]); ++it; return v;
+}
+__device__ __forceinline__ unsigned units_of(int nwg, int G, int c) { return (c >= 0 && c < G && c < nwg) ? (unsigned)((nwg - c + G - 1) / G) : 0u; }
 
 __device__ __forceinline__ void p0_prologue(const Args& a, LAS unsigned char* lds, int G, int bid, int tid) {
     const int wave = tid >> 6, lane = tid & 63;
@@ -515,16 +543,21 @@
     }
     float* rss0 = (float*)(ws + WS_RSS0); float* rss1 = (float*)(ws + WS_RSS1); float* rss2 = (float*)(ws + WS_RSS2);
     bf16* XB = (bf16*)(ws + WS_XB);
-    for (int m = gw; m < T; m += NGW) {
-        const float* xr = (m < TP) ? a.in[0] + (size_t)m * D : a.in[1] + (size_t)(m - TP) * D;
-        const f32x4* x4 = (const f32x4*)xr + lane; f32x4 v[4]; float s = 0.f;
-#pragma unroll
-        for (int j = 0; j < 4; ++j) { v[j] = x4[64 * j]; s += (v[j][0] * v[j][0] + v[j][1] * v[j][1]) + (v[j][2] * v[j][2] + v[j][3] * v[j][3]); }
-        s = wave_sum(s);
-        if (lane == 0) { rss0[m] = s; rss1[m] = 0.f; rss2[m] = 0.f; }
-        v2u* o8 = (v2u*)(XB + (size_t)m * D) + lane;
-#pragma unroll
-        for (int j = 0; j < 4; ++j) { v2u w; w.x = pk2(v[j][0], v[j][1]); w.y = pk2(v[j][2], v[j][3]); o8[64 * j] = w; }
+    for (int m0 = gw; m0 < T; m0 += 2 * NGW) {
+        f32x4 v[2][4]; float ssq[2];
+#pragma unroll
+        for (int u = 0; u < 2; ++u) { const int m = m0 + u * NGW; if (m < T) { const float* xr = (m < TP) ? a.in[0] + (size_t)m * D : a.in[1] + (size_t)(m - TP) * D; const f32x4* x4 = (const f32x4*)xr + lane;
+#pragma unroll
+            for (int j = 0; j < 4; ++j) v[u][j] = __builtin_nontemporal_load(x4 + 64 * j); } }
+#pragma unroll
+        for (int u = 0; u < 2; ++u) { const int m = m0 + u * NGW; if (m < T) { float sq = 0.f;
+#pragma unroll
+            for (int j = 0; j < 4; ++j) sq += (v[u][j][0] * v[u][j][0] + v[u][j][1] * v[u][j][1]) + (v[u][j][2] * v[u][j][2] + v[u][j][3] * v[u][j][3]);
+            ssq[u] = wave_sum(sq);
+            if (lane == 0) { rss0[m] = ssq[u]; rss1[m] = 0.f; rss2[m] = 0.f; }
+            v2u* o8 = (v2u*)(XB + (size_t)m * D) + lane;
+#pragma unroll
+            for (int j = 0; j < 4; ++j) { v2u w; w.x = pk2(v[u][j][0], v[u][j][1]); w.y = pk2(v[u][j][2], v[u][j][3]); o8[64 * j] = w; } } }
     }
     const size_t gtid = (size_t)bid * 512 + tid, nthr = (size_t)G * 512;
     float* rot = (float*)(ws + WS_ROT);
@@ -541,35 +574,35 @@
 
 __device__ __forceinline__ int crow(int r, int hi) { return (r & 3) + 8 * (r >> 2) + 4 * hi; }
 constexpr int KS_STRIDE = 144, VT_OFF = 384 * KS_STRIDE, VT_STRIDE = 776;
-__device__ __forceinline__ void attn_prompt_unit(LAS unsigned char* lds, const bf16* Q, const bf16* Kb, const bf16* Vb, bf16* OG, float* ML, int unit, int tid) {
-    const int b = unit / 192; int rem = unit % 192; const int g = rem / 64; rem %= 64; const int h = rem / 16, x = rem % 16;
-    const int dsh = 2 * g, d = 1 << dsh, nblk = 16 >> dsh, r = x / nblk, qb = x % nblk, i0 = qb * 256;
-    const int hc = (4 * g + h) * 64;
-    __syncthreads();
-    if (tid < 384) {
-        const int s = tid, i = i0 - 128 + s;
-        v4u kv[8], vv[8];
-        if (i >= 0) { const size_t row = (size_t)b * 4096 + (size_t)i * d + r; const v4u* kp = (const v4u*)(Kb + row * 768 + hc); const v4u* vp = (const v4u*)(Vb + row * 768 + hc);
-#pragma unroll
-            for (int j = 0; j < 8; ++j) { kv[j] = kp[j]; vv[j] = vp[j]; } }
-        else {
-#pragma unroll
-            for (int j = 0; j < 8; ++j) { kv[j] = (v4u){0u, 0u, 0u, 0u}; vv[j] = (v4u){0u, 0u, 0u, 0u}; } }
-#pragma unroll
-        for (int j = 0; j < 8; ++j) *(LAS v4u*)(lds + s * KS_STRIDE + 16 * j) = kv[j];
-#pragma unroll
-        for (int j = 0; j < 8; ++j)
-#pragma unroll
-            for (int e = 0; e < 4; ++e) { const unsigned w = vv[j][e];
-                *(LAS unsigned short*)(lds + VT_OFF + (8 * j + 2 * e) * VT_STRIDE + s * 2) = (unsigned short)(w & 0xffffu);
-                *(LAS unsigned short*)(lds + VT_OFF + (8 * j + 2 * e + 1) * VT_STRIDE + s * 2) = (unsigned short)(w >> 16); }
-    }
-    __syncthreads();
+struct AttnU { int b, g, h, d, r, i0, hc; };
+__device__ __forceinline__ AttnU attn_decode(int unit) {
+    AttnU u; u.b = unit / 192; int rem = unit % 192; u.g = rem / 64; rem %= 64; u.h = rem / 16; const int x = rem % 16;
+    const int dsh = 2 * u.g, nblk = 16 >> dsh; u.d = 1 << dsh; u.r = x / nblk; u.i0 = (x % nblk) * 256; u.hc = (4 * u.g + u.h) * 64; return u;
+}
+__device__ __forceinline__ void attn_load(const AttnU& u, const bf16* Kb, const bf16* Vb, int tid, v4u (&kv)[6], v4u (&vv)[6]) {
+#pragma unroll
+    for (int k = 0; k < 6; ++k) { const int q = tid + 512 * k, s = q >> 3, c = q & 7, i = u.i0 - 128 + s;
+        if (i >= 0) { const size_t off = ((size_t)u.b * 4096 + (size_t)i * u.d + u.r) * 768 + u.hc + 8 * c; kv[k] = *(const v4u*)(Kb + off); vv[k] = *(const v4u*)(Vb + off); }
+        else { kv[k] = (v4u){0u, 0u, 0u, 0u}; vv[k] = (v4u){0u, 0u, 0u, 0u}; } }
+}
+__device__ __forceinline__ void attn_write(LAS unsigned char* lds, int tid, const v4u (&kv)[6], const v4u (&vv)[6]) {
+#pragma unroll
+    for (int k = 0; k < 6; ++k) { const int q = tid + 512 * k, s = q >> 3, c = q & 7;
+        *(LAS v4u*)(lds + s * KS_STRIDE + 16 * c) = kv[k];
+#pragma unroll
+        for (int e = 0; e < 4; ++e) { const unsigned w = vv[k][e];
+            *(LAS unsigned short*)(lds + VT_OFF + (8 * c + 2 * e) * VT_STRIDE + s * 2) = (unsigned short)(w & 0xffffu);
+            *(LAS unsigned short*)(lds + VT_OFF + (8 * c + 2 * e + 1) * VT_STRIDE + s * 2) = (unsigned short)(w >> 16); } }
+}
+__device__ __forceinline__ void attn_qload(const AttnU& u, const bf16* Q, int tid, bf16x8 (&qf)[4]) {
     const int w = tid >> 6, lane = tid & 63, ql = lane & 31, hi = lane >> 5;
-    const int iq = i0 + 32 * w + ql; const size_t qrow = (size_t)b * 4096 + (size_t)iq * d + r;
-    bf16x8 qf[4];
-#pragma unroll
-    for (int kk = 0; kk < 4; ++kk) qf[kk] = *(const bf16x8*)(Q + qrow * 768 + hc + 16 * kk + 8 * hi);
+    const size_t qrow = (size_t)u.b * 4096 + (size_t)(u.i0 + 32 * w + ql) * u.d + u.r;
+#pragma unroll
+    for (int kk = 0; kk < 4; ++kk) qf[kk] = *(const bf16x8*)(Q + qrow * 768 + u.hc + 16 * kk + 8 * hi);
+}
+__device__ __forceinline__ void attn_compute(LAS unsigned char* lds, const AttnU& u, const bf16x8 (&qf)[4], bf16* OG, float* ML, int tid) {
+    const int w = tid >> 6, lane = tid & 63, ql = lane & 31, hi = lane >> 5;
+    const size_t qrow = (size_t)u.b * 4096 + (size_t)(u.i0 + 32 * w + ql) * u.d + u.r;
     f32x16 S[5];
 #pragma unroll
     for (int j = 0; j < 5; ++j) {
@@ -579,13 +612,18 @@
         for (int kk = 0; kk < 4; ++kk) { const bf16x8 af = *(const LAS bf16x8*)(lds + (32 * (w + j) + ql) * KS_STRIDE + (16 * kk + 8 * hi) * 2);
             S[j] = __builtin_amdgcn_mfma_f32_32x32x16_bf16(af, qf[kk], S[j], 0, 0, 0); }
     }
+    const bool first = (u.i0 == 0);
+#pragma unroll
+    for (int e = 0; e < 16; ++e) { const int kl = crow(e, hi); if (kl < ql) S[0][e] = -INFINITY; if (kl > ql) S[4][e] = -INFINITY; }
+#pragma unroll
+    for (int j = 0; j < 4; ++j) if (first && (w + j < 4)) {
+#pragma unroll
+        for (int e = 0; e < 16; ++e) S[j][e] = -INFINITY; }
     float mx = -INFINITY;
 #pragma unroll
     for (int j = 0; j < 5; ++j)
 #pragma unroll
-        for (int e = 0; e < 16; ++e) { const int kl = crow(e, hi); const int rel = 128 + ql - 32 * j - kl; const int ik = i0 - 128 + 32 * (w + j) + kl;
-            const bool valid = (rel >= 0) && (rel <= 128) && (ik >= 0);
-            S[j][e] = valid ? S[j][e] : -INFINITY; mx = fmaxf(mx, S[j][e]); }
+        for (int e = 0; e < 16; ++e) mx = fmaxf(mx, S[j][e]);
     mx = fmaxf(mx, __shfl_xor(mx, 32));
     float l = 0.f;
 #pragma unroll
@@ -600,7 +638,7 @@
     for (int j = 0; j < 5; ++j)
 #pragma unroll
         for (int c = 0; c < 2; ++c) {
-            v4u pw; pw.x = pk2(S[j][8 * c + 0], S[j][8 * c + 1]); pw.y = pk2(S[j][8 * c + 2], S[j][8 * c + 3]); pw.z = pk2(S[j][8 * c + 4], S[j][8 * c + 5]); pw.w = pk2(S[j][8 * c + 6], S[j][8 * c + 7]);
+            v4u pw; pw.x = pg8::cvt_pk_bf16(S[j][8 * c + 0], S[j][8 * c + 1]); pw.y = pg8::cvt_pk_bf16(S[j][8 * c + 2], S[j][8 * c + 3]); pw.z = pg8::cvt_pk_bf16(S[j][8 * c + 4], S[j][8 * c + 5]); pw.w = pg8::cvt_pk_bf16(S[j][8 * c + 6], S[j][8 * c + 7]);
             const bf16x8 pf = __builtin_bit_cast(bf16x8, pw);
             const int s0 = 32 * (w + j) + 16 * c + 4 * hi;
 #pragma unroll
@@ -610,60 +648,65 @@
                 O[dt] = __builtin_amdgcn_mfma_f32_32x32x16_bf16(__builtin_bit_cast(bf16x8, vw), pf, O[dt], 0, 0, 0); }
         }
     const float inv = 1.f / l;
-    bf16* og = OG + ((size_t)g * T + qrow) * 256 + h * 64;
+    bf16* og = OG + ((size_t)u.g * T + qrow) * 256 + u.h * 64;
 #pragma unroll
     for (int dt = 0; dt < 2; ++dt)
 #pragma unroll
-        for (int q4 = 0; q4 < 4; ++q4) { v2u w2; w2.x = pk2(O[dt][4 * q4] * inv, O[dt][4 * q4 + 1] * inv); w2.y = pk2(O[dt][4 * q4 + 2] * inv, O[dt][4 * q4 + 3] * inv);
+        for (int q4 = 0; q4 < 4; ++q4) { v2u w2; w2.x = pg8::cvt_pk_bf16(O[dt][4 * q4] * inv, O[dt][4 * q4 + 1] * inv); w2.y = pg8::cvt_pk_bf16(O[dt][4 * q4 + 2] * inv, O[dt][4 * q4 + 3] * inv);
             *(v2u*)(og + 32 * dt + 8 * q4 + 4 * hi) = w2; }
-    if (hi == 0) { float* ml = ML + (((size_t)g * T + qrow) * 4 + h) * 2; ml[0] = mx; ml[1] = l; }
-}
-
-__device__ __forceinline__ void attn_sample_task(const Args& a, const bf16* Q, const bf16* Kb, const bf16* Vb, bf16* OG, float* ML, int task, int lane) {
-    const int b = task / 12, g = (task % 12) >> 2, s = task & 3;
+    if (hi == 0) { float* ml = ML + (((size_t)u.g * T + qrow) * 4 + u.h) * 2; ml[0] = mx; ml[1] = l; }
+}
+
+__device__ __forceinline__ void attn_sample_g12(const Args& a, LAS unsigned char* lds, const bf16* Q, const bf16* Kb, const bf16* Vb, bf16* OG, float* ML, int b, int g, int tid) {
+    const int w = tid >> 6, lane = tid & 63, s = w >> 1, half = w & 1;
     const int W = 128 << (2 * g), d = 1 << (2 * g);
-    const float* ck = a.in[2 + 2 * g] + (size_t)b * W * 256 + lane * 4; const float* cv = a.in[3 + 2 * g] + (size_t)b * W * 256 + lane * 4;
+    const char* ck = (const char*)(a.in[2 + 2 * g] + (size_t)b * W * 256); const char* cv = (const char*)(a.in[3 + 2 * g] + (size_t)b * W * 256); const unsigned voff = (unsigned)lane * 16u;
     const size_t row = (size_t)TP + b * 4 + s; const int head = lane >> 4, dl = (lane & 15) * 4;
     const int hcol = (4 * g + head) * 64 + dl;
     float q[4]; { const v2u qw = *(const v2u*)(Q + row * 768 + hcol); q[0] = bfl(qw.x); q[1] = bfh(qw.x); q[2] = bfl(qw.y); q[3] = bfh(qw.y); }
     float m = -INFINITY, l = 0.f, o[4] = {0.f, 0.f, 0.f, 0.f};
+    const int jbeg = half * 65, jend = half ? 129 : 65;
 #pragma unroll 1
-    for (int j0 = 0; j0 < 136; j0 += 8) {
-        f32x4 kk[8], vv[8];
-#pragma unroll
-        for (int jj = 0; jj < 8; ++jj) { const int j = j0 + jj; int idx = W + s - d * j; if (j > 128) idx = 0;
+    for (int j0 = jbeg; j0 < jend; j0 += 16) {
+        f32x4 kk[16], vv[16];
+#pragma unroll
+        for (int jj = 0; jj < 16; ++jj) { const int j = j0 + jj; int idx = W + s - d * j; if (j >= jend) idx = 0;
             if (idx >= W) { const size_t r2 = (size_t)TP + b * 4 + (idx - W); const v2u kw = *(const v2u*)(Kb + r2 * 768 + hcol), vw = *(const v2u*)(Vb + r2 * 768 + hcol);
                 kk[jj] = (f32x4){bfl(kw.x), bfh(kw.x), bfl(kw.y), bfh(kw.y)}; vv[jj] = (f32x4){bfl(vw.x), bfh(vw.x), bfl(vw.y), bfh(vw.y)}; }
-            else { kk[jj] = *(const f32x4*)(ck + (size_t)idx * 256); vv[jj] = *(const f32x4*)(cv + (size_t)idx * 256); } }
-        float sc[8]; float cm = -INFINITY;
-#pragma unroll
-        for (int jj = 0; jj < 8; ++jj) { float t = (kk[jj][0] * q[0] + kk[jj][1] * q[1]) + (kk[jj][2] * q[2] + kk[jj][3] * q[3]);
+            else { const int ui = __builtin_amdgcn_readfirstlane(idx); kk[jj] = __builtin_nontemporal_load((const f32x4*)(ck + (size_t)ui * 1024 + voff)); vv[jj] = __builtin_nontemporal_load((const f32x4*)(cv + (size_t)ui * 1024 + voff)); } }
+        float sc[16]; float cm = -INFINITY;
+#pragma unroll
+        for (int jj = 0; jj < 16; ++jj) { float t = (kk[jj][0] * q[0] + kk[jj][1] * q[1]) + (kk[jj][2] * q[2] + kk[jj][3] * q[3]);
             t += __shfl_xor(t, 1); t += __shfl_xor(t, 2); t += __shfl_xor(t, 4); t += __shfl_xor(t, 8);
-            sc[jj] = (j0 + jj <= 128) ? t : -INFINITY; cm = fmaxf(cm, sc[jj]); }
+            sc[jj] = (j0 + jj < jend) ? t : -INFINITY; cm = fmaxf(cm, sc[jj]); }
         const float mn = fmaxf(m, cm), scale = __builtin_amdgcn_exp2f(m - mn);
         l *= scale; o[0] *= scale; o[1] *= scale; o[2] *= scale; o[3] *= scale;
 #pragma unroll
-        for (int jj = 0; jj < 8; ++jj) { const float p = __builtin_amdgcn_exp2f(sc[jj] - mn); l += p; o[0] += p * vv[jj][0]; o[1] += p * vv[jj][1]; o[2] += p * vv[jj][2]; o[3] += p * vv[jj][3]; }
+        for (int jj = 0; jj < 16; ++jj) { const float p = __builtin_amdgcn_exp2f(sc[jj] - mn); l += p; o[0] += p * vv[jj][0]; o[1] += p * vv[jj][1]; o[2] += p * vv[jj][2]; o[3] += p * vv[jj][3]; }
         m = mn;
     }
-    const float inv = 1.f / l;
-    v2u w2; w2.x = pk2(o[0] * inv, o[1] * inv); w2.y = pk2(o[2] * inv, o[3] * inv);
-    *(v2u*)(OG + ((size_t)g * T + row) * 256 + head * 64 + dl) = w2;
-    if ((lane & 15) == 0) { float* ml = ML + (((size_t)g * T + row) * 4 + head) * 2; ml[0] = m; ml[1] = l; }
-}
-
+    LAS float* P = (LAS float*)lds;
+    if (half) { LAS float* pp = P + (w * 64 + lane) * 6; pp[0] = m; pp[1] = l; pp[2] = o[0]; pp[3] = o[1]; pp[4] = o[2]; pp[5] = o[3]; }
+    __syncthreads();
+    if (!half) { const LAS float* pp = P + ((w + 1) * 64 + lane) * 6; const float m1 = pp[0], l1 = pp[1];
+        const float M = fmaxf(m, m1), a0 = __builtin_amdgcn_exp2f(m - M), a1 = __builtin_amdgcn_exp2f(m1 - M);
+        const float lt = a0 * l + a1 * l1, inv = 1.f / lt;
+        v2u w2; w2.x = pk2((a0 * o[0] + a1 * pp[2]) * inv, (a0 * o[1] + a1 * pp[3]) * inv); w2.y = pk2((a0 * o[2] + a1 * pp[4]) * inv, (a0 * o[3] + a1 * pp[5]) * inv);
+        *(v2u*)(OG + ((size_t)g * T + row) * 256 + head * 64 + dl) = w2;
+        if ((lane & 15) == 0) { float* ml = ML + (((size_t)g * T + row) * 4 + head) * 2; ml[0] = M; ml[1] = lt; } }
+}
 template <int NTOK, bool SAMPLE> __device__ __forceinline__ void conv_unit(const Args& a, LAS unsigned char* lds, const bf16* U, bf16* CONVF, const float (&cw)[31], int unit, int tid) {
     const int c = tid; float win[NTOK + 30];
-    size_t row0;
-    if (!SAMPLE) { row0 = (size_t)unit * NTOK; const int t0 = (int)(row0 & 4095);
-#pragma unroll
-        for (int jr = 0; jr < NTOK + 30; ++jr) { const int t = t0 - 30 + jr; win[jr] = (t >= 0) ? bf2f_g(U[(row0 - 30 + jr) * 512 + c]) : 0.f; } }
-    else { row0 = (size_t)TP + (size_t)unit * 4; const float* st = a.in[8] + (size_t)unit * 30 * 512 + c;
-#pragma unroll
-        for (int jr = 0; jr < 30; ++jr) win[jr] = st[jr * 512];
-#pragma unroll
-        for (int jr = 0; jr < NTOK; ++jr) win[30 + jr] = bf2f_g(U[(row0 + jr) * 512 + c]); }
-    const float cb = a.in[18][c];
+    size_t row0; const unsigned vo2 = (unsigned)c * 2u, vo4 = (unsigned)c * 4u;
+    if (!SAMPLE) { row0 = (size_t)unit * NTOK; const int t0 = (int)(row0 & 4095); const char* ub = (const char*)(U + row0 * 512);
+#pragma unroll
+        for (int jr = 0; jr < NTOK + 30; ++jr) { const int t = t0 - 30 + jr; win[jr] = (t >= 0) ? bf2f_g(*(const unsigned short*)(ub + (jr - 30) * 1024 + vo2)) : 0.f; } }
+    else { row0 = (size_t)TP + (size_t)unit * 4; const char* st = (const char*)(a.in[8] + (size_t)unit * 30 * 512); const char* ub = (const char*)(U + row0 * 512);
+#pragma unroll
+        for (int jr = 0; jr < 30; ++jr) win[jr] = *(const float*)(st + jr * 2048 + vo4);
+#pragma unroll
+        for (int jr = 0; jr < NTOK; ++jr) win[30 + jr] = bf2f_g(*(const unsigned short*)(ub + jr * 1024 + vo2)); }
+    const float cb = *(const float*)((const char*)a.in[18] + vo4);
     LAS float* yb = (LAS float*)lds;
     __syncthreads();
 #pragma unroll
@@ -685,15 +728,15 @@
             for (int i = 0; i < 8; ++i) { y[i] -= mu; q += y[i] * y[i]; }
             const float rstd = __builtin_amdgcn_rsqf(wave_sum(q) * (1.f / 512.f) + 1e-6f);
 #pragma unroll
-            for (int i = 0; i < 8; ++i) { const int cc = lane + 64 * i; const float z = y[i] * rstd * a.in[19][cc] + a.in[20][cc];
+            for (int i = 0; i < 8; ++i) { const int cc = lane + 64 * i; const float z = y[i] * rstd * *(const float*)((const char*)a.in[19] + i * 256 + (unsigned)lane * 4u) + *(const float*)((const char*)a.in[20] + i * 256 + (unsigned)lane * 4u);
                 const float sw = z * __builtin_amdgcn_rcpf(1.f + __builtin_amdgcn_exp2f(-1.4426950408889634f * z));
                 CONVF[(row0 + t) * 512 + cc] = (bf16)f2bf(sw); }
         }
     }
 }
 
-__device__ __forceinline__ void combine_groups(const bf16* OG, const float* ML, bf16* BATT, size_t gtid, size_t nthr) {
-    for (size_t i = gtid; i < (size_t)T * 32; i += nthr) {
+__device__ __forceinline__ void combine_groups(const bf16* OG, const float* ML, bf16* BATT, size_t row_lo, size_t row_hi, size_t gtid, size_t nthr) {
+    for (size_t i = row_lo * 32 + gtid; i < row_hi * 32; i += nthr) {
         const size_t row = i >> 5; const int c8 = (int)(i & 31), h = c8 >> 3;
         float mg[3], lg[3]; v4u og[3];
 #pragma unroll
@@ -803,72 +846,102 @@
 
     if (IN(0)) { p0_prologue(args, lds, G, bid, tid); }
     SEAM(0);
+    const bf16* W1 = (const bf16*)(ws + WS_W1); const bf16* W2 = (const bf16*)(ws + WS_W2); const bf16* W3 = (const bf16*)(ws + WS_W3); const bf16* W4A = (const bf16*)(ws + WS_W4A);
+    const bf16* W4B = (const bf16*)(ws + WS_W4B); const bf16* W5 = (const bf16*)(ws + WS_W5); const bf16* W6 = (const bf16*)(ws + WS_W6); const bf16* W7 = (const bf16*)(ws + WS_W7);
+#define GEMM(EPI, Aop, Bop, Nn, Kk, nM_, pmoff, Gs, cs, Eobj) do { pg8::Gemm g_{Aop, Bop, T, Nn, Kk}; pg8::SubOrder S_; S_.init(nM_, (Nn) / 256, pmoff, Gs, cs); \
+        pg8::gemm_phase<EPI, pg8::SubOrder, true, true>(lds, g_, S_, Eobj); } while (0)
     if (IN(1)) {
-        pg8::Gemm g{XB, (const bf16*)(ws + WS_W1), T, 2 * FF, D}; pg8::StaticOrder S; S.init(T, 2 * FF, G, bid);
         pg8::EpiSwiGLU E{rss0, ACT};
-        pg8::gemm_phase<pg8::EpiSwiGLU, pg8::StaticOrder, true, true>(lds, g, S, E);
-        filler(args, fctl, 1, units_of((T / 256) * (2 * FF / 256), G, bid), (unsigned)((T / 256) * (2 * FF / 256)), MISC, tid);
+        GEMM(pg8::EpiSwiGLU, XB, W1, 2 * FF, D, 64, 0, G, bid, E);
+        GEMM(pg8::EpiSwiGLU, XB, W1, 2 * FF, D, 2, 64, 44, bid - 128, E);
+        filler(args, fctl, 1, units_of(64 * 22, G, bid) + units_of(44, 44, bid - 128), 64 * 22 + 44, MISC, tid);
     }
     SEAM(1);
     if (IN(2)) {
-        pg8::Gemm g{ACT, (const bf16*)(ws + WS_W2), T, D, FF}; pg8::StaticOrder S; S.init(T, D, G, bid);
         pg8::EpiResid<true> E{args.in[0], args.in[1] - (size_t)TP * D, X1, X1B, rss1, 0.5f};
-        pg8::gemm_phase<pg8::EpiResid<true>, pg8::StaticOrder, true, true>(lds, g, S, E);
-        filler(args, fctl, 2, units_of((T / 256) * 4, G, bid), (unsigned)((T / 256) * 4), MISC, tid);
+        GEMM(pg8::EpiResid<true>, ACT, W2, D, FF, 64, 0, G, bid, E);
     }
     SEAM(2);
     if (IN(3)) {
-        pg8::Gemm g{X1B, (const bf16*)(ws + WS_W3), T, NIN, D}; pg8::StaticOrder S; S.init(T, NIN, G, bid);
-        pg8::EpiIn E{rss1, Ub, Qb, Gb, args.in[14], (const float*)(ws + WS_QKN), (const float*)(ws + WS_ROT), args.out};
-        pg8::gemm_phase<pg8::EpiIn, pg8::StaticOrder, true, true>(lds, g, S, E);
-        filler(args, fctl, 3, units_of((T / 256) * (NIN / 256), G, bid), (unsigned)((T / 256) * (NIN / 256)), MISC, tid);
+        { pg8::EpiIn E{rss1, Ub, Qb, Gb, args.in[14], (const float*)(ws + WS_QKN), (const float*)(ws + WS_ROT), args.out};
+          GEMM(pg8::EpiIn, X1B, W3, NIN, D, 64, 0, G - 8, bid < G - 8 ? bid : -1, E); }
+        { pg8::EpiResid<true> E{args.in[0], args.in[1] - (size_t)TP * D, X1, X1B, rss1, 0.5f};
+          GEMM(pg8::EpiResid<true>, ACT, W2, D, FF, 2, 64, 8, bid - (G - 8), E); }
+        filler(args, fctl, 3, units_of(64 * 21, G - 8, bid < G - 8 ? bid : 1 << 30) + units_of(8, 8, bid - (G - 8)), 64 * 21 + 8, MISC, tid);
     }
     SEAM(3);
     if (IN(4)) {
-        for (int u = bid; u < 768; u += G) attn_prompt_unit(lds, Qb, Kb, Vb, OG, ML, u, tid);
-        for (int u = bid; u < 192; u += G) attn_sample_task(args, Qb, Kb, Vb, OG, ML, u * 8 + (tid >> 6), tid & 63);
-        float cw[31];
-#pragma unroll
-        for (int j = 0; j < 31; ++j) cw[j] = args.in[17][j * 512 + tid];
-        for (int u = bid; u < 1024; u += G) conv_unit<16, false>(args, lds, Ub, CONVF, cw, u, tid);
-        for (int u = bid; u < 128; u += G) conv_unit<4, true>(args, lds, Ub, CONVF, cw, u, tid);
+        { pg8::EpiIn E{rss1, Ub, Qb, Gb, args.in[14], (const float*)(ws + WS_QKN), (const float*)(ws + WS_ROT), args.out};
+          GEMM(pg8::EpiIn, X1B, W3, NIN, D, 2, 64, 42, bid, E); }
+        int it = 0; unsigned id = grab(fctl + 64 * 20, MISC, it, tid);
+        {
+            v4u kv[6], vv[6]; AttnU cur = attn_decode(id < 768u ? (int)id : 0);
+            if (id < 768u) attn_load(cur, Kb, Vb, tid, kv, vv);
+            while (id < 768u) {
+                __syncthreads();
+                attn_write(lds, tid, kv, vv);
+                __syncthreads();
+                bf16x8 qf[4]; attn_qload(cur, Qb, tid, qf);
+                const unsigned nid = grab(fctl + 64 * 20, MISC, it, tid);
+                const AttnU nxt = attn_decode(nid < 768u ? (int)nid : 0);
+                if (nid < 768u) attn_load(nxt, Kb, Vb, tid, kv, vv);
+                attn_compute(lds, cur, qf, OG, ML, tid);
+                cur = nxt; id = nid;
+            }
+        }
+        {   float cw[31];
+#pragma unroll
+            for (int j = 0; j < 31; ++j) cw[j] = *(const float*)((const char*)args.in[17] + j * 2048 + (unsigned)tid * 4u);
+            while (id < 768u + 512u) { conv_unit<32, false>(args, lds, Ub, CONVF, cw, (int)id - 768, tid); id = grab(fctl + 64 * 20, MISC, it, tid); }
+        }
     }
     SEAM(4);
     if (IN(5)) {
-        combine_groups(OG, ML, BATT, (size_t)bid * 512 + tid, (size_t)G * 512);
+        combine_groups(OG, ML, BATT, 0, TP, (size_t)bid * 512 + tid, (size_t)G * 512);
         __syncthreads();
-        pg8::Gemm g{CONVF, (const bf16*)(ws + WS_W4A), T, D, 512}; pg8::StaticOrder S; S.init(T, D, G, bid);
-        pg8::EpiGateA E{Gb, TMP};
-        pg8::gemm_phase<pg8::EpiGateA, pg8::StaticOrder, true, true>(lds, g, S, E);
-        filler(args, fctl, 5, units_of((T / 256) * 4, G, bid), (unsigned)((T / 256) * 4), MISC, tid);
+        { pg8::EpiGateA E{Gb, TMP}; GEMM(pg8::EpiGateA, CONVF, W4A, D, 512, 64, 0, G, bid, E); }
+        int it = 0; int tq = tid; asm volatile("" : "+v"(tq));
+        for (;;) { const unsigned id = grab(fctl + 64 * 21, MISC, it, tq); if (id >= 512u) break;
+            if (id < 384u) attn_sample_g12(args, lds, Qb, Kb, Vb, OG, ML, (int)(id / 3u), (int)(id % 3u), tq);
+            else { float cw[31];
+#pragma unroll
+                for (int j = 0; j < 31; ++j) cw[j] = *(const float*)((const char*)args.in[17] + j * 2048 + (unsigned)tq * 4u);
+                conv_unit<4, true>(args, lds, Ub, CONVF, cw, (int)id - 384, tq); } }
     }
     SEAM(5);
     if (IN(6)) {
-        pg8::Gemm g{BATT, (const bf16*)(ws + WS_W4B), T, D, 256}; pg8::StaticOrder S; S.init(T, D, G, bid);
-        pg8::EpiGateB E{Gb, TMP, MIX};
-        pg8::gemm_phase<pg8::EpiGateB, pg8::StaticOrder, true, true>(lds, g, S, E);
-        filler(args, fctl, 6, units_of((T / 256) * 4, G, bid), (unsigned)((T / 256) * 4), MISC, tid);
+        { pg8::EpiGateB E{Gb, TMP, MIX}; GEMM(pg8::EpiGateB, BATT, W4B, D, 256, 64, 0, G, bid, E); }
+        combine_groups(OG, ML, BATT, TP, T, (size_t)bid * 512 + tid, (size_t)G * 512);
+        __syncthreads();
+        { pg8::EpiGateA E{Gb, TMP}; GEMM(pg8::EpiGateA, CONVF, W4A, D, 512, 2, 64, 8, bid, E); }
+        filler(args, fctl, 6, 1u + units_of(8, 8, bid), 256 + 8, MISC, tid);
     }
     SEAM(6);
     if (IN(7)) {
-        pg8::Gemm g{MIX, (const bf16*)(ws + WS_W5), T, D, D}; pg8::StaticOrder S; S.init(T, D, G, bid);
-        pg8::EpiResid<true> E{X1, X1, X2, X2B, rss2, 1.0f};
-        pg8::gemm_phase<pg8::EpiResid<true>, pg8::StaticOrder, true, true>(lds, g, S, E);
-        filler(args, fctl, 7, units_of((T / 256) * 4, G, bid), (unsigned)((T / 256) * 4), MISC, tid);
+        { pg8::EpiResid<true> E{X1, X1, X2, X2B, rss2, 1.0f}; GEMM(pg8::EpiResid<true>, MIX, W5, D, D, 64, 0, G, bid, E); }
+        { pg8::EpiGateB E{Gb, TMP, MIX}; GEMM(pg8::EpiGateB, BATT, W4B, D, 256, 2, 64, 8, bid, E); }
+        filler(args, fctl, 7, 1u + units_of(8, 8, bid), 256 + 8, MISC, tid);
     }
     SEAM(7);
     if (IN(8)) {
-        pg8::Gemm g{X2B, (const bf16*)(ws + WS_W6), T, 2 * FF, D}; pg8::StaticOrder S; S.init(T, 2 * FF, G, bid);
-        pg8::EpiSwiGLU E{rss2, ACT};
-        pg8::gemm_phase<pg8::EpiSwiGLU, pg8::StaticOrder, true, true>(lds, g, S, E);
-        filler(args, fctl, 8, units_of((T / 256) * (2 * FF / 256), G, bid), (unsigned)((T / 256) * (2 * FF / 256)), MISC, tid);
+        { pg8::EpiSwiGLU E{rss2, ACT}; GEMM(pg8::EpiSwiGLU, X2B, W6, 2 * FF, D, 64, 0, G - 8, bid < G - 8 ? bid : -1, E); }
+        { pg8::EpiResid<true> E{X1, X1, X2, X2B, rss2, 1.0f}; GEMM(pg8::EpiResid<true>, MIX, W5, D, D, 2, 64, 8, bid - (G - 8), E); }
+        filler(args, fctl, 8, units_of(64 * 22, G - 8, bid < G - 8 ? bid : 1 << 30) + units_of(8, 8, bid - (G - 8)), 64 * 22 + 8, MISC, tid);
     }
     SEAM(8);
     if (IN(9)) {
-        pg8::Gemm g{ACT, (const bf16*)(ws + WS_W7), T, D, FF}; pg8::StaticOrder S; S.init(T, D, G, bid);
         pg8::EpiResid<false> E{X2, X2, args.out, nullptr, nullptr, 0.5f};
-        pg8::gemm_phase<pg8::EpiResid<false>, pg8::StaticOrder, true, true>(lds, g, S, E);
-        filler(args, fctl, 9, units_of((T / 256) * 4, G, bid), 0u, MISC, tid);
+        GEMM(pg8::EpiResid<false>, ACT, W7, D, FF, 64, 0, G, bid, E);
+    }
+    SEAM(9);
+    if (IN(10)) {
+        { pg8::EpiSwiGLU E{rss2, ACT}; GEMM(pg8::EpiSwiGLU, X2B, W6, 2 * FF, D, 2, 64, 44, bid, E); }
+        filler(args, fctl, 10, units_of(44, 44, bid), 44, MISC, tid);
+    }
+    SEAM(10);
+    if (IN(11)) {
+        { pg8::EpiResid<false> E{X2, X2, args.out, nullptr, nullptr, 0.5f}; GEMM(pg8::EpiResid<false>, ACT, W7, D, FF, 2, 64, 8, bid, E); }
+        filler(args, fctl, 11, 0u, 0u, MISC, tid);
     }
 #undef IN
 #undef SEAM
@@ -891,9 +964,9 @@
     Args a{};
     for (int i = 0; i < 27; ++i) a.in[i] = (const float*)d_in[i];
     a.out = (float*)d_out; a.ws = (unsigned char*)d_ws;
+    if (hipMemsetAsync((char*)d_ws + WS_BAR, 0, WS_BAR_BYTES, stream) != hipSuccess) { fprintf(stderr, "kernel_launch: memset failed\n"); return; }
 #if MK_N_LAUNCHES == 1
     a.ph_lo = 0; a.ph_hi = N_PHASES;
-    if (hipMemsetAsync((char*)d_ws + WS_BAR, 0, WS_BAR_BYTES, stream) != hipSuccess) { fprintf(stderr, "kernel_launch: memset failed\n"); return; }
     hipLaunchKernelGGL(mk_fwd, dim3(grid), dim3(512), LDS_BYTES, stream, a);
 #else
     for (int p = 0; p < N_PHASES; ++p) { a.ph_lo = p; a.ph_hi = p + 1; hipLaunchKernelGGL(mk_fwd, dim3(grid), dim3(512), LDS_BYTES, stream, a); }
```

After: 1.401 ms. 1.09x faster.
